# Optimization experiments

Measured on AMD Instinct MI355X. Metric: run time of the kernel, lower is better.

Reference implementation:

```python
"""One inference step of a 4-layer hybrid streaming encoder trunk (interleaved Mamba-2 SSD / short gated conv).

Layer i uses token mixer (i mod 2): even layers use a Mamba-2 SSD mixer, odd layers use an LFM2-style short gated
convolution mixer. Every mixer branch carries its own SiLU gate path, so there is no separate channel mixer. Each
layer is h = h + mixer(RMSNorm(h)), and one final RMSNorm follows the stack. 16 learned meta tokens are prepended to
the new streams (group i) and dropped from y_prompt. Every mixer is per-frame causal, which also satisfies chunk-causality.

Inputs:
  x_prompt       (BATCH, SEQ, D_MODEL)            first frames of new streams
  x_sample       (DEC_BATCH, DEC_SEQ, D_MODEL)    next frames of running streams
  state_ssm      (N_SSD, DEC_BATCH, N_HEADS, HEAD_DIM, D_STATE)   SSD recurrent states
  state_ssd_conv (N_SSD, DEC_BATCH, SSD_CONV-1, CONV_DIM)         last pre-conv x/B/C rows
  state_sc_conv  (N_SC, DEC_BATCH, SC_CONV-1, SC_WIDTH)           last conv-input rows (C * v)
  followed by the weights (see setup_inputs).
Returns the tuple
  (y_prompt (BATCH, SEQ, D_MODEL), y_sample (DEC_BATCH, DEC_SEQ, D_MODEL),
   new_state_ssm_prompt (N_SSD, BATCH, N_HEADS, HEAD_DIM, D_STATE),
   new_state_ssd_conv_prompt (N_SSD, BATCH, SSD_CONV-1, CONV_DIM),
   new_state_sc_conv_prompt (N_SC, BATCH, SC_CONV-1, SC_WIDTH),
   new_state_ssm_sample (N_SSD, DEC_BATCH, N_HEADS, HEAD_DIM, D_STATE),
   new_state_ssd_conv_sample (N_SSD, DEC_BATCH, SSD_CONV-1, CONV_DIM),
   new_state_sc_conv_sample (N_SC, DEC_BATCH, SC_CONV-1, SC_WIDTH))
"""
import jax, jax.numpy as jnp
from jax import lax
import numpy as np

D_MODEL = 4096
BATCH = 4
SEQ = 4096
DEPTH = 4
DEC_BATCH = 8
DEC_SEQ = 16

CHUNK = 64
N_META = 16
SSD_EXPAND = 2
D_INNER = SSD_EXPAND * D_MODEL
HEAD_DIM = 64
N_HEADS = D_INNER // HEAD_DIM
N_GROUPS = 8
HEADS_PER_GROUP = N_HEADS // N_GROUPS
D_STATE = 128
SSD_CONV = 4
CONV_DIM = D_INNER + 2 * N_GROUPS * D_STATE
SSD_PROJ = 2 * D_INNER + 2 * N_GROUPS * D_STATE + N_HEADS
SC_WIDTH = D_MODEL
SC_CONV = 3
SC_PROJ = 4 * SC_WIDTH
N_SSD = (DEPTH + 1) // 2
N_SC = DEPTH // 2
EPS = 1e-5
DT_MIN = 1e-3
DT_MAX = 1e-1


def rmsnorm(x, w):
    xf = x.astype(jnp.float32)
    y = xf * lax.rsqrt(jnp.mean(xf * xf, axis=-1, keepdims=True) + EPS)
    return (y * w.astype(jnp.float32)).astype(x.dtype)


def causal_dwconv(u, buf, w):
    K = w.shape[0]
    L = u.shape[1]
    full = jnp.concatenate([buf.astype(u.dtype), u], axis=1)
    out = full[:, 0:L] * w[0]
    for k in range(1, K):
        out = out + full[:, k:k + L] * w[k]
    return out, full[:, L:]


def ssd_scan(xdt, a, bm, cm, h0):
    b, L = a.shape[:2]
    nc = L // CHUNK

    def to_chunks(t):
        return jnp.moveaxis(t.reshape((b, nc, CHUNK) + t.shape[2:]), 1, 0)

    causal = jnp.tril(jnp.ones((CHUNK, CHUNK), dtype=bool))[:, :, None, None]

    def step(h, inp):
        xc, ac, bc, cc = inp
        a_cs = jnp.cumsum(ac, axis=1)
        seg = a_cs[:, :, None] - a_cs[:, None, :]
        decay = jnp.exp(jnp.where(causal, seg, -jnp.inf))
        cb = jnp.einsum('btgn,bsgn->btsg', cc, bc)
        y = jnp.einsum('btsg,btsgh,bsghp->btghp', cb, decay, xc)
        y = y + jnp.einsum('btgn,bghpn->btghp', cc, h) * jnp.exp(a_cs)[..., None]
        to_end = jnp.exp(a_cs[:, -1:] - a_cs)
        h = h * jnp.exp(a_cs[:, -1])[..., None, None] + jnp.einsum('bsgn,bsgh,bsghp->bghpn', bc, to_end, xc)
        return h, y

    h, ys = lax.scan(step, h0, (to_chunks(xdt), to_chunks(a), to_chunks(bm), to_chunks(cm)))
    y = jnp.moveaxis(ys, 0, 1).reshape(xdt.shape)
    return y, h


def ssd_mixer(u, conv_buf, h0, w_in, conv_w, conv_b, dt_bias, a_log, d_skip, norm_w, w_out):
    b, L, _ = u.shape
    f32 = jnp.float32
    proj = u @ w_in
    z, xbc, dt_raw = jnp.split(proj, [D_INNER, D_INNER + CONV_DIM], axis=-1)
    xbc, new_buf = causal_dwconv(xbc, conv_buf, conv_w)
    xbc = jax.nn.silu(xbc + conv_b)
    xs, bm, cm = jnp.split(xbc, [D_INNER, D_INNER + N_GROUPS * D_STATE], axis=-1)
    xs = xs.astype(f32).reshape(b, L, N_GROUPS, HEADS_PER_GROUP, HEAD_DIM)
    bm = bm.astype(f32).reshape(b, L, N_GROUPS, D_STATE)
    cm = cm.astype(f32).reshape(b, L, N_GROUPS, D_STATE)
    dt = jax.nn.softplus(dt_raw.astype(f32) + dt_bias.astype(f32)).reshape(b, L, N_GROUPS, HEADS_PER_GROUP)
    A = -jnp.exp(a_log.astype(f32)).reshape(N_GROUPS, HEADS_PER_GROUP)
    pad = (-L) % CHUNK
    def padf(t):
        return jnp.pad(t, [(0, 0), (pad, 0)] + [(0, 0)] * (t.ndim - 2))
    h0g = h0.astype(f32).reshape(b, N_GROUPS, HEADS_PER_GROUP, HEAD_DIM, D_STATE)
    y, h = ssd_scan(padf(xs * dt[..., None]), padf(dt * A), padf(bm), padf(cm), h0g)
    y = y[:, pad:] + xs * d_skip.astype(f32).reshape(N_GROUPS, HEADS_PER_GROUP, 1)
    y = y.reshape(b, L, N_GROUPS, D_INNER // N_GROUPS) * jax.nn.silu(z.astype(f32)).reshape(b, L, N_GROUPS, D_INNER // N_GROUPS)
    y = y * lax.rsqrt(jnp.mean(y * y, axis=-1, keepdims=True) + EPS)
    y = (y.reshape(b, L, D_INNER) * norm_w.astype(f32)).astype(u.dtype)
    h = h.reshape(b, N_HEADS, HEAD_DIM, D_STATE).astype(u.dtype)
    return y @ w_out, new_buf, h


def shortconv_mixer(u, conv_buf, w_in, conv_w, w_out):
    g, bgate, cgate, v = jnp.split(u @ w_in, 4, axis=-1)
    cv, new_buf = causal_dwconv(cgate * v, conv_buf, conv_w)
    y = jax.nn.silu(g) * bgate * cv
    return y @ w_out, new_buf


def trunk(h, ssm_states, ssd_bufs, sc_bufs, ln_w, ssd_w_in, ssd_conv_w, ssd_conv_b, ssd_dt_bias,
          ssd_a_log, ssd_d_skip, ssd_norm_w, ssd_w_out, sc_w_in, sc_conv_w, sc_w_out, final_norm_w):
    new_ssm, new_ssd_buf, new_sc_buf = [], [], []
    for i in range(DEPTH):
        j = i // 2
        u = rmsnorm(h, ln_w[i])
        if i % 2 == 0:
            out, buf, st = ssd_mixer(u, ssd_bufs[j], ssm_states[j], ssd_w_in[j], ssd_conv_w[j], ssd_conv_b[j],
                                     ssd_dt_bias[j], ssd_a_log[j], ssd_d_skip[j], ssd_norm_w[j], ssd_w_out[j])
            new_ssm.append(st)
            new_ssd_buf.append(buf)
        else:
            out, buf = shortconv_mixer(u, sc_bufs[j], sc_w_in[j], sc_conv_w[j], sc_w_out[j])
            new_sc_buf.append(buf)
        h = h + out
    y = rmsnorm(h, final_norm_w)
    return y, jnp.stack(new_ssm), jnp.stack(new_ssd_buf), jnp.stack(new_sc_buf)


def setup_inputs(seed: int = 0) -> dict:
    key = jax.random.key(seed)
    ks = jax.random.split(key, 24)
    f32 = jnp.float32
    nrm = lambda k, s, sc: jax.random.normal(k, s, f32) * sc
    dt0 = jnp.exp(jax.random.uniform(ks[10], (N_SSD, N_HEADS), f32, np.log(DT_MIN), np.log(DT_MAX)))
    return {
        'x_prompt': nrm(ks[0], (BATCH, SEQ, D_MODEL), 1.0),
        'x_sample': nrm(ks[1], (DEC_BATCH, DEC_SEQ, D_MODEL), 1.0),
        'state_ssm': nrm(ks[2], (N_SSD, DEC_BATCH, N_HEADS, HEAD_DIM, D_STATE), 0.1),
        'state_ssd_conv': nrm(ks[3], (N_SSD, DEC_BATCH, SSD_CONV - 1, CONV_DIM), 1.0),
        'state_sc_conv': nrm(ks[4], (N_SC, DEC_BATCH, SC_CONV - 1, SC_WIDTH), 1.0),
        'meta_tokens': nrm(ks[5], (N_META, D_MODEL), 1.0),
        'ln_w': 1.0 + nrm(ks[6], (DEPTH, D_MODEL), 0.02),
        'ssd_w_in': nrm(ks[7], (N_SSD, D_MODEL, SSD_PROJ), D_MODEL ** -0.5),
        'ssd_conv_w': nrm(ks[8], (N_SSD, SSD_CONV, CONV_DIM), SSD_CONV ** -0.5),
        'ssd_conv_b': nrm(ks[9], (N_SSD, CONV_DIM), 0.02),
        'ssd_dt_bias': dt0 + jnp.log(-jnp.expm1(-dt0)),
        'ssd_a_log': jnp.log(jax.random.uniform(ks[11], (N_SSD, N_HEADS), f32, 1.0, 16.0)),
        'ssd_d_skip': 1.0 + nrm(ks[12], (N_SSD, N_HEADS), 0.1),
        'ssd_norm_w': 1.0 + nrm(ks[13], (N_SSD, D_INNER), 0.02),
        'ssd_w_out': nrm(ks[14], (N_SSD, D_INNER, D_MODEL), D_INNER ** -0.5),
        'sc_w_in': nrm(ks[15], (N_SC, D_MODEL, SC_PROJ), D_MODEL ** -0.5),
        'sc_conv_w': nrm(ks[16], (N_SC, SC_CONV, SC_WIDTH), SC_CONV ** -0.5),
        'sc_w_out': nrm(ks[17], (N_SC, SC_WIDTH, D_MODEL), SC_WIDTH ** -0.5),
        'final_norm_w': 1.0 + nrm(ks[18], (D_MODEL,), 0.02),
    }


def reference(x_prompt, x_sample, state_ssm, state_ssd_conv, state_sc_conv, meta_tokens, ln_w, ssd_w_in,
              ssd_conv_w, ssd_conv_b, ssd_dt_bias, ssd_a_log, ssd_d_skip, ssd_norm_w, ssd_w_out,
              sc_w_in, sc_conv_w, sc_w_out, final_norm_w):
    weights = (ln_w, ssd_w_in, ssd_conv_w, ssd_conv_b, ssd_dt_bias, ssd_a_log, ssd_d_skip, ssd_norm_w,
               ssd_w_out, sc_w_in, sc_conv_w, sc_w_out, final_norm_w)
    dt = x_prompt.dtype
    b = x_prompt.shape[0]
    meta = jnp.broadcast_to(meta_tokens.astype(dt)[None], (b, N_META, D_MODEL))
    h_p = jnp.concatenate([meta, x_prompt], axis=1)
    ssm0 = jnp.zeros((N_SSD, b, N_HEADS, HEAD_DIM, D_STATE), dt)
    ssdbuf0 = jnp.zeros((N_SSD, b, SSD_CONV - 1, CONV_DIM), dt)
    scbuf0 = jnp.zeros((N_SC, b, SC_CONV - 1, SC_WIDTH), dt)
    y_p, ssm_p, ssdbuf_p, scbuf_p = trunk(h_p, ssm0, ssdbuf0, scbuf0, *weights)
    y_prompt = y_p[:, N_META:]
    y_sample, ssm_s, ssdbuf_s, scbuf_s = trunk(x_sample, state_ssm, state_ssd_conv, state_sc_conv, *weights)
    return (y_prompt, y_sample, ssm_p, ssdbuf_p, scbuf_p, ssm_s, ssdbuf_s, scbuf_s)
```

## Files before the change

### kernel.hip

```cpp
#include <hip/hip_runtime.h>
#include <cstdio>
#include <cstdint>

#ifndef MK_N_LAUNCHES
#define MK_N_LAUNCHES 1
#endif

namespace pg8 {
#define PG8_LAS __attribute__((address_space(3)))
typedef unsigned short bf16_t;
typedef short bf16x8 __attribute__((ext_vector_type(8)));
typedef float f32x4 __attribute__((ext_vector_type(4)));
typedef unsigned u32x4 __attribute__((ext_vector_type(4)));
constexpr int M_MAIN_PANELS = 64;
constexpr int BM = 256, BK = 64, HALF = 128, HTB = HALF * BK * 2  , STAGE_BYTES = 8 * HTB, NXCD = 8, WGM = 8;

__host__ __device__ __forceinline__ int lds_byte(int r, int c) { const int st = (r >> 4) * 2 + (c >> 5), rr = r & 15, cc = c & 31, ob = rr * 64 + cc * 2; return st * 1024 + (ob ^ (((ob >> 9) & 1) << 5)); }
__host__ __device__ __forceinline__ void stage_rc(int b, int& R, int& C) { const int st = b / 1024, sb = b % 1024, swz = sb ^ (((sb >> 9) & 1) << 5); R = (st >> 1) * 16 + swz / 64; C = (st & 1) * 32 + (swz % 64) / 2; }
__host__ __device__ __forceinline__ int perm32(int rho) { const int n = rho >> 4, i = rho & 15; return 8 * (i >> 2) + 4 * n + (i & 3); }

struct Unit { int pm, pn, kt0, nkt; };
struct Gemm { const bf16_t* A; const bf16_t* Bt; int M, N, K; };

struct StaticOrder {
    int nM, nN, nwg, G, c, nktf, wgm;
    __host__ __device__ void init(int M, int N, int K, int G_, int c_) { nM = M / BM; nN = N / BM; nwg = nM * nN; G = G_; c = c_; nktf = K / BK; wgm = WGM; }
    __host__ __device__ __forceinline__ void main_unit(int L, Unit& u) const {
        int wgid = L; { const int q = nwg / NXCD, r = nwg % NXCD, xcd = wgid % NXCD, off = wgid / NXCD; wgid = (xcd < r ? xcd * (q + 1) : r * (q + 1) + (xcd - r) * q) + off; }
        const int nig = wgm * nN, ngrp = (nM / wgm) > 0 ? (nM / wgm) : 1; int gid = wgid / nig; gid = gid < ngrp ? gid : ngrp - 1;
        const int fm = gid * wgm, gsz = (gid == ngrp - 1) ? (nM - fm) : wgm, w = wgid - gid * nig;
        u.pm = fm + (w % gsz); u.pn = w / gsz; u.kt0 = 0; u.nkt = nktf;
    }
    __host__ __device__ __forceinline__ bool next(int i, Unit& u) const {
        const long L = (long)i * G + c; if (L >= nwg) return false;
        main_unit((int)L, u); return true;
    }
    __device__ __forceinline__ void a_ready(const Unit&) const {}
    __device__ __forceinline__ void done(const Unit&) const {}
    __device__ __forceinline__ unsigned fetch(int) const { return 0u; }
    __device__ __forceinline__ void commit(int, unsigned) const {}
    __device__ __forceinline__ bool resolve(int i, Unit& u) const { return next(i, u); }
};
struct TailSplitOrder : StaticOrder {
    int KS;
    __host__ __device__ __forceinline__ bool next(int i, Unit& u) const {
        const long L = (long)i * G + c; const bool is_main = L < nwg; const long mi = L - nwg;
        if (!is_main && mi >= (long)nN * KS) return false;
        Unit a; main_unit(is_main ? (int)L : 0, a);
        const int mn = nktf / KS, mpn = (int)(mi / KS), mks = (int)(mi % KS);
        u.pm = is_main ? a.pm : nM; u.pn = is_main ? a.pn : mpn; u.kt0 = is_main ? 0 : mks * mn; u.nkt = is_main ? nktf : mn;
        return true;
    }
    __device__ __forceinline__ bool resolve(int i, Unit& u) const { return next(i, u); }
};

struct DynOrder : TailSplitOrder {
    unsigned* ctr; PG8_LAS unsigned* slot; bool dyn;
    __device__ __forceinline__ void setup(unsigned* ctr_, PG8_LAS unsigned* slot_) { ctr = ctr_; slot = slot_; dyn = (G % 8 == 0) && G >= 8; }
    __device__ __forceinline__ bool entry(int k, Unit& u) const {
        const int x = c & 7; const int nmain = (nwg - x + 7) / 8; const bool is_main = k < nmain; const long mi = (long)(k - nmain) * 8 + x;
        if (!is_main && (KS == 0 || mi >= (long)nN * KS)) return false;
        Unit a; main_unit(is_main ? k * 8 + x : 0, a);
        const int ks_ = KS ? KS : 1, mn = nktf / ks_, mpn = (int)(mi / ks_), mks = (int)(mi % ks_);
        u.pm = is_main ? a.pm : nM; u.pn = is_main ? a.pn : mpn; u.kt0 = is_main ? 0 : mks * mn; u.nkt = is_main ? nktf : mn;
        return true;
    }
    __device__ __forceinline__ bool next(int i, Unit& u) const { return dyn ? entry(c >> 3, u) : TailSplitOrder::next(i, u); }
    __device__ __forceinline__ unsigned fetch(int) const { unsigned k = 0u; if (dyn && threadIdx.x == 0) k = (unsigned)(G >> 3) + __hip_atomic_fetch_add(ctr + 64 * (c & 7), 1u, __ATOMIC_RELAXED, __HIP_MEMORY_SCOPE_AGENT); return k; }
    __device__ __forceinline__ void commit(int ui, unsigned k) const { if (dyn && threadIdx.x == 0) slot[(ui + 1) & 1] = k; }
    __device__ __forceinline__ bool resolve(int i, Unit& u) const { if (!dyn) return TailSplitOrder::next(i, u); const int k = __builtin_amdgcn_readfirstlane((int)slot[i & 1]); return entry(k, u); }
};

__device__ __forceinline__ unsigned cvt_pk_bf16(float lo, float hi) { unsigned r; asm volatile("v_cvt_pk_bf16_f32 %0, %1, %2" : "=v"(r) : "v"(lo), "v"(hi)); return r; }

struct EpiSsdIn {
    static constexpr bool PERM = true, AFTER_DRAIN = false, KSCALE = false;
    bf16_t* Z; bf16_t* XBC; float* DTRAW; const float* RSTD;
    __device__ __forceinline__ void operator()(const f32x4 (&acc)[2][2][4][2], const Unit& u, int wr, int wc, int fr, int fq) const {
        const int row0 = u.pm * BM + wr * 64 + fr;
        if (u.pn < 32) {
            const int col0 = u.pn * BM + wc * 32 + 8 * fq;
            float rsv[2][4];
#pragma unroll
            for (int ai = 0; ai < 2; ++ai)
#pragma unroll
                for (int m = 0; m < 4; ++m) rsv[ai][m] = RSTD[row0 + ai * HALF + m * 16];
#pragma unroll
            for (int ai = 0; ai < 2; ++ai)
#pragma unroll
                for (int m = 0; m < 4; ++m) { bf16_t* rowp = Z + (size_t)(row0 + ai * HALF + m * 16) * 8192 + col0; const float rs = rsv[ai][m];
#pragma unroll
                    for (int bj = 0; bj < 2; ++bj) { float g[8];
#pragma unroll
                        for (int e = 0; e < 8; ++e) { const float x = acc[ai][bj][m][e >> 2][e & 3] * rs; g[e] = x * __builtin_amdgcn_rcpf(1.f + __builtin_amdgcn_exp2f(-1.44269504f * x)); }
                        u32x4 w; w.x = cvt_pk_bf16(g[0], g[1]); w.y = cvt_pk_bf16(g[2], g[3]); w.z = cvt_pk_bf16(g[4], g[5]); w.w = cvt_pk_bf16(g[6], g[7]);
                        *(u32x4*)(rowp + bj * HALF) = w; } }
        } else if (u.pn < 72) {
            const int col0 = (u.pn - 32) * BM + wc * 32 + 8 * fq;
#pragma unroll
            for (int ai = 0; ai < 2; ++ai)
#pragma unroll
                for (int m = 0; m < 4; ++m) { bf16_t* rowp = XBC + (size_t)(row0 + ai * HALF + m * 16) * 10240 + col0;
#pragma unroll
                    for (int bj = 0; bj < 2; ++bj) { const f32x4 v0 = acc[ai][bj][m][0], v1 = acc[ai][bj][m][1];
                        u32x4 w; w.x = cvt_pk_bf16(v0[0], v0[1]); w.y = cvt_pk_bf16(v0[2], v0[3]); w.z = cvt_pk_bf16(v1[0], v1[1]); w.w = cvt_pk_bf16(v1[2], v1[3]);
                        *(u32x4*)(rowp + bj * HALF) = w; } }
        } else {
            const int col0 = wc * 32 + 8 * fq;
#pragma unroll
            for (int ai = 0; ai < 2; ++ai)
#pragma unroll
                for (int m = 0; m < 4; ++m) { float* rowp = DTRAW + (size_t)(row0 + ai * HALF + m * 16) * 128 + col0;
                    *(f32x4*)(rowp) = acc[ai][0][m][0]; *(f32x4*)(rowp + 4) = acc[ai][0][m][1]; }
        }
    }
};
struct EpiBf16Plain {
    static constexpr bool PERM = true, AFTER_DRAIN = false, KSCALE = false;
    bf16_t* O; int ldc;
    __device__ __forceinline__ void operator()(const f32x4 (&acc)[2][2][4][2], const Unit& u, int wr, int wc, int fr, int fq) const {
        const int row0 = u.pm * BM + wr * 64 + fr, col0 = u.pn * BM + wc * 32 + 8 * fq;
#pragma unroll
        for (int ai = 0; ai < 2; ++ai)
#pragma unroll
            for (int m = 0; m < 4; ++m) { bf16_t* rowp = O + (size_t)(row0 + ai * HALF + m * 16) * ldc + col0;
#pragma unroll
                for (int bj = 0; bj < 2; ++bj) { const f32x4 v0 = acc[ai][bj][m][0], v1 = acc[ai][bj][m][1];
                    u32x4 w; w.x = cvt_pk_bf16(v0[0], v0[1]); w.y = cvt_pk_bf16(v0[2], v0[3]); w.z = cvt_pk_bf16(v1[0], v1[1]); w.w = cvt_pk_bf16(v1[2], v1[3]);
                    *(u32x4*)(rowp + bj * HALF) = w; } }
    }
};
struct EpiScIn {
    static constexpr bool PERM = true, AFTER_DRAIN = false, KSCALE = false;
    bf16_t* GC; const float* RSTD; float* SLAB;
    __device__ __forceinline__ void operator()(const f32x4 (&acc)[2][2][4][2], const Unit& u, int wr, int wc, int fr, int fq) const {
        const int j0 = u.pn * 64 + wc * 16 + fq * 4;
        if (u.pm >= M_MAIN_PANELS) {
            float* sl = SLAB + (size_t)(u.kt0 / u.nkt) * (256 * 16384) + (size_t)(wr * 64 + fr) * 16384 + j0;
#pragma unroll
            for (int ai = 0; ai < 2; ++ai)
#pragma unroll
                for (int m = 0; m < 4; ++m) { float* p = sl + (size_t)(ai * HALF + m * 16) * 16384;
                    *(f32x4*)(p) = acc[ai][0][m][0]; *(f32x4*)(p + 4096) = acc[ai][0][m][1]; *(f32x4*)(p + 8192) = acc[ai][1][m][0]; *(f32x4*)(p + 12288) = acc[ai][1][m][1]; }
            return;
        }
        const int row0 = u.pm * BM + wr * 64 + fr;
        float rsv[2][4];
#pragma unroll
        for (int ai = 0; ai < 2; ++ai)
#pragma unroll
            for (int m = 0; m < 4; ++m) rsv[ai][m] = RSTD[row0 + ai * HALF + m * 16];
#pragma unroll
        for (int ai = 0; ai < 2; ++ai)
#pragma unroll
            for (int m = 0; m < 4; ++m) { const int row = row0 + ai * HALF + m * 16; const float rs = rsv[ai][m], rs2 = rs * rs;
                const f32x4 g = acc[ai][0][m][0], b = acc[ai][0][m][1], c = acc[ai][1][m][0], v = acc[ai][1][m][1]; float gb[4], cv[4];
#pragma unroll
                for (int e = 0; e < 4; ++e) { const float x = g[e] * rs; gb[e] = x * __builtin_amdgcn_rcpf(1.f + __builtin_amdgcn_exp2f(-1.44269504f * x)) * (b[e] * rs); cv[e] = c[e] * v[e] * rs2; }
                u32x4 w; w.x = cvt_pk_bf16(gb[0], gb[1]); w.y = cvt_pk_bf16(gb[2], gb[3]); w.z = cvt_pk_bf16(cv[0], cv[1]); w.w = cvt_pk_bf16(cv[2], cv[3]);
                *(u32x4*)(GC + (size_t)row * 8192 + 2 * j0) = w; }
    }
};
struct EpiNone {
    static constexpr bool PERM = true, AFTER_DRAIN = false, KSCALE = false;
    __device__ __forceinline__ void operator()(const f32x4 (&acc)[2][2][4][2], const Unit&, int, int, int, int) const {
#pragma unroll
        for (int ai = 0; ai < 2; ++ai)
#pragma unroll
            for (int bj = 0; bj < 2; ++bj)
#pragma unroll
                for (int m = 0; m < 4; ++m) { asm volatile("" :: "v"(acc[ai][bj][m][0]), "v"(acc[ai][bj][m][1])); }
    }
};
__device__ __forceinline__ void kscale_prep(const float* CG, const Unit& u, PG8_LAS float* tbl) {
    int tid = threadIdx.x; asm volatile("" : "+v"(tid));
    if (tid < 256) { const float* p = CG + ((size_t)u.pm * BM + tid) * 8; const f32x4 a = *(const f32x4*)p, b = *(const f32x4*)(p + 4);
        f32x4 ra, rb; ra[0] = b[3]; ra[1] = a[0] * __builtin_amdgcn_rcpf(a[1]); ra[2] = a[1] * __builtin_amdgcn_rcpf(a[2]); ra[3] = a[2] * __builtin_amdgcn_rcpf(a[3]);
        rb[0] = a[3] * __builtin_amdgcn_rcpf(b[0]); rb[1] = b[0] * __builtin_amdgcn_rcpf(b[1]); rb[2] = b[1] * __builtin_amdgcn_rcpf(b[2]); rb[3] = b[2] * __builtin_amdgcn_rcpf(b[3]);
        *(PG8_LAS f32x4*)(tbl + tid * 8) = ra; *(PG8_LAS f32x4*)(tbl + tid * 8 + 4) = rb; }
}
__device__ __forceinline__ void kscale_step(f32x4 (&acc)[2][2][4][2], const PG8_LAS float* tbl, int g, int, int) {
    int tz = threadIdx.x; asm volatile("" : "+v"(tz)); const int wr = tz >> 8, fr = tz & 15;
#pragma unroll
    for (int ai = 0; ai < 2; ++ai)
#pragma unroll
        for (int m = 0; m < 4; ++m) { const int r = ai * HALF + wr * 64 + m * 16 + fr; const float ratio = tbl[r * 8 + g];
#pragma unroll
            for (int bj = 0; bj < 2; ++bj)
#pragma unroll
                for (int n = 0; n < 2; ++n) acc[ai][bj][m][n] = acc[ai][bj][m][n] * ratio; }
}
struct EpiResid {
    static constexpr bool PERM = true, AFTER_DRAIN = false, KSCALE = false;
    bf16_t* H; float* SSQ; float* SLAB;
    __device__ __forceinline__ void operator()(const f32x4 (&acc)[2][2][4][2], const Unit& u, int wr, int wc, int fr, int fq) const {
        const int row0 = u.pm * BM + wr * 64 + fr, col0 = u.pn * BM + wc * 32 + 8 * fq;
        if (u.pm >= M_MAIN_PANELS) {
            float* sl = SLAB + (size_t)(u.kt0 / u.nkt) * (256 * 4096) + (size_t)(wr * 64 + fr) * 4096 + col0;
#pragma unroll
            for (int ai = 0; ai < 2; ++ai)
#pragma unroll
                for (int m = 0; m < 4; ++m)
#pragma unroll
                    for (int bj = 0; bj < 2; ++bj) { float* p = sl + (size_t)(ai * HALF + m * 16) * 4096 + bj * HALF; *(f32x4*)p = acc[ai][bj][m][0]; *(f32x4*)(p + 4) = acc[ai][bj][m][1]; }
            return;
        }
        const unsigned off0 = ((unsigned)row0 * 4096u + (unsigned)col0) * 2u;
        const char* hb = (const char*)H;
#pragma unroll
        for (int ai = 0; ai < 2; ++ai) {
            u32x4 old[4][2];
#pragma unroll
            for (int m = 0; m < 4; ++m)
#pragma unroll
                for (int bj = 0; bj < 2; ++bj) old[m][bj] = *(const u32x4*)(hb + (off0 + (unsigned)((ai * HALF + m * 16) * 4096 + bj * HALF) * 2u));
#pragma unroll
            for (int m = 0; m < 4; ++m) { const int row = row0 + ai * HALF + m * 16; float ss = 0.f;
#pragma unroll
                for (int bj = 0; bj < 2; ++bj) { const u32x4 o = old[m][bj];
                    f32x4 v0 = acc[ai][bj][m][0], v1 = acc[ai][bj][m][1];
                    v0[0] += __uint_as_float(o.x << 16); v0[1] += __uint_as_float(o.x & 0xffff0000u); v0[2] += __uint_as_float(o.y << 16); v0[3] += __uint_as_float(o.y & 0xffff0000u);
                    v1[0] += __uint_as_float(o.z << 16); v1[1] += __uint_as_float(o.z & 0xffff0000u); v1[2] += __uint_as_float(o.w << 16); v1[3] += __uint_as_float(o.w & 0xffff0000u);
                    ss += (v0[0] * v0[0] + v0[1] * v0[1]) + (v0[2] * v0[2] + v0[3] * v0[3]) + (v1[0] * v1[0] + v1[1] * v1[1]) + (v1[2] * v1[2] + v1[3] * v1[3]);
                    u32x4 w; w.x = cvt_pk_bf16(v0[0], v0[1]); w.y = cvt_pk_bf16(v0[2], v0[3]); w.z = cvt_pk_bf16(v1[0], v1[1]); w.w = cvt_pk_bf16(v1[2], v1[3]);
                    *(u32x4*)((char*)H + (off0 + (unsigned)((ai * HALF + m * 16) * 4096 + bj * HALF) * 2u)) = w; }
                ss += __shfl_xor(ss, 16); ss += __shfl_xor(ss, 32);
                if (fq == 0) SSQ[(size_t)row * 64 + u.pn * 4 + wc] = ss; }
        }
    }
};

struct EpiResidN {
    static constexpr bool PERM = true, AFTER_DRAIN = false, KSCALE = true;
    EpiResid R; const float* CG;
    __device__ __forceinline__ void prep(const Unit& u, PG8_LAS float* tbl) const { kscale_prep(CG, u, tbl); }
    __device__ __forceinline__ void operator()(f32x4 (&acc)[2][2][4][2], const Unit& u, int, int, int, int, const PG8_LAS float* tbl) const {
        int tz = threadIdx.x; asm volatile("" : "+v"(tz)); const int wid = tz >> 6, lane = tz & 63, wr = wid >> 2, wc = wid & 3, fr = lane & 15, fq = lane >> 4;
        const int g = (u.pm >= M_MAIN_PANELS) ? (u.kt0 >> 4) : 7;
#pragma unroll
        for (int ai = 0; ai < 2; ++ai)
#pragma unroll
            for (int m = 0; m < 4; ++m) { const PG8_LAS float* tr = tbl + (ai * HALF + wr * 64 + m * 16 + fr) * 8; float c = tr[0];
                for (int k = 7; k > g; --k) c *= tr[k];
#pragma unroll
                for (int bj = 0; bj < 2; ++bj)
#pragma unroll
                    for (int n = 0; n < 2; ++n) acc[ai][bj][m][n] = acc[ai][bj][m][n] * c; }
        R(acc, u, wr, wc, fr, fq);
    }
};

template <class Epi, class Sched, bool ALIGN_EPI = false, bool SP2 = false>
__device__ __forceinline__ void gemm_phase(PG8_LAS unsigned char* lds, const Gemm g, const Sched& S, const Epi& E) {
    const int tid = threadIdx.x, wid = __builtin_amdgcn_readfirstlane(tid >> 6), lane = tid & 63, wr = wid >> 2, wc = wid & 3, fr = lane & 15, fq = lane >> 4;
    const int K = g.K;
    unsigned voffA, voffB;
    { int R, C; stage_rc(tid * 16, R, C); const int Rb = Epi::PERM ? ((R & ~31) + perm32(R & 31)) : R; voffA = (unsigned)(R * K + C) * 2u; voffB = (unsigned)(Rb * K + C) * 2u; }
    const size_t rstep = (size_t)64 * K * 2;
    const size_t kstep = (size_t)(BK * 2);
    const size_t hstep = (size_t)HALF * K * 2;
    const size_t tstep = 2 * hstep;
    const unsigned ldsw = (unsigned)wid * 1024u;
    const int aoff = lds_byte(wr * 64 + fr, fq * 8), boff = lds_byte(wc * 32 + fr, fq * 8);
#define PG8_SA(b, h) (((b) * 2 + (h)) * HTB)
#define PG8_SB(b, h) ((4 + (b) * 2 + (h)) * HTB)
#define PG8_STAGE(bufoff, gbase, voff) do { _Pragma("unroll") for (int _i = 0; _i < 2; ++_i) \
        __builtin_amdgcn_global_load_lds((const unsigned*)((const char*)(gbase) + (size_t)_i * rstep + (voff)), (PG8_LAS unsigned*)(lds + (bufoff) + ldsw + _i * 8192), 16, 0, 0); } while (0)
#define PG8_LDA(dst, b, h) do { _Pragma("unroll") for (int m = 0; m < 4; ++m) _Pragma("unroll") for (int k = 0; k < 2; ++k) dst[m][k] = *(const PG8_LAS bf16x8*)(lds + PG8_SA(b, h) + aoff + m * 2048 + k * 1024); } while (0)
#define PG8_LDB(dst, b, h) do { _Pragma("unroll") for (int n = 0; n < 2; ++n) _Pragma("unroll") for (int k = 0; k < 2; ++k) dst[n][k] = *(const PG8_LAS bf16x8*)(lds + PG8_SB(b, h) + boff + n * 2048 + k * 1024); } while (0)
#define PG8_MMA(ai, bj, At, Bt) do { __builtin_amdgcn_s_setprio(1); _Pragma("unroll") for (int m = 0; m < 4; ++m) _Pragma("unroll") for (int n = 0; n < 2; ++n) _Pragma("unroll") for (int k = 0; k < 2; ++k) \
        acc[ai][bj][m][n] = __builtin_amdgcn_mfma_f32_16x16x32_bf16(Bt[n][k], At[m][k], acc[ai][bj][m][n], 0, 0, 0); __builtin_amdgcn_s_setprio(0); } while (0)
#define PG8_WAIT_V(n) asm volatile("s_waitcnt vmcnt(" #n ")" ::: "memory")
#define PG8_WAIT_L(n) asm volatile("s_waitcnt lgkmcnt(" #n ")" ::: "memory")
#define PG8_BAR __builtin_amdgcn_s_barrier()
#define PG8_SCHED __builtin_amdgcn_sched_barrier(0)
    Unit cur, nxt; int ui = 0;
    if (!S.next(0, cur)) return;
    PG8_LAS float* const ktbl = (PG8_LAS float*)(lds + STAGE_BYTES);
    f32x4 acc[2][2][4][2];
#pragma unroll
    for (int a = 0; a < 2; ++a)
#pragma unroll
        for (int b = 0; b < 2; ++b)
#pragma unroll
            for (int m = 0; m < 4; ++m)
#pragma unroll
                for (int n = 0; n < 2; ++n) acc[a][b][m][n] = (f32x4){0.f, 0.f, 0.f, 0.f};
    bf16x8 At[4][2], B0[2][2], B1[2][2];
    const char* cA = (const char*)g.A + (size_t)cur.pm * tstep + (size_t)cur.kt0 * kstep; const char* cB = (const char*)g.Bt + (size_t)cur.pn * tstep + (size_t)cur.kt0 * kstep;
    S.a_ready(cur);
    if constexpr (Epi::KSCALE) E.prep(cur, ktbl);
    if constexpr (SP2) {
        PG8_STAGE(PG8_SB(0, 0), cB, voffB); PG8_STAGE(PG8_SB(0, 1), cB + hstep, voffB); PG8_STAGE(PG8_SA(0, 0), cA, voffA); PG8_STAGE(PG8_SA(0, 1), cA + hstep, voffA);
        if (wr == 1) PG8_BAR;
        PG8_WAIT_V(2); PG8_BAR;
        PG8_STAGE(PG8_SB(1, 0), cB + kstep, voffB); PG8_STAGE(PG8_SA(1, 0), cA + kstep, voffA); PG8_STAGE(PG8_SB(1, 1), cB + hstep + kstep, voffB);
        PG8_WAIT_V(6); PG8_BAR;
    } else {
        PG8_STAGE(PG8_SB(0, 0), cB, voffB); PG8_STAGE(PG8_SA(0, 0), cA, voffA); PG8_STAGE(PG8_SB(0, 1), cB + hstep, voffB); PG8_STAGE(PG8_SA(0, 1), cA + hstep, voffA);
        if (wr == 1) PG8_BAR;
        PG8_WAIT_V(4); PG8_BAR;
        PG8_STAGE(PG8_SB(1, 0), cB + kstep, voffB); PG8_STAGE(PG8_SA(1, 0), cA + kstep, voffA); PG8_STAGE(PG8_SB(1, 1), cB + hstep + kstep, voffB);
        PG8_WAIT_V(6); PG8_BAR;
    }
    for (;;) {
        const unsigned kclaim = S.fetch(ui);
        bool has_next = false; const char* nA = cA; const char* nB = cB;
        const int nt = cur.nkt;
        for (int t = 0; t < nt; t += 2) {
            const bool last = (t == nt - 2);
            if (t == (nt > 4 ? 2 : 0)) S.commit(ui, kclaim);
            if (last) { has_next = S.resolve(ui + 1, nxt);
                if (has_next) { nA = (const char*)g.A + (size_t)nxt.pm * tstep + (size_t)nxt.kt0 * kstep; nB = (const char*)g.Bt + (size_t)nxt.pn * tstep + (size_t)nxt.kt0 * kstep; } }
            const char* a1 = cA + (size_t)(t + 1) * kstep;
            const char* a2 = last ? nA : cA + (size_t)(t + 2) * kstep; const char* b2 = last ? nB : cB + (size_t)(t + 2) * kstep;
            const char* a3 = a2 + kstep; const char* b3 = b2 + kstep;
            if (last && has_next) S.a_ready(nxt);
            if constexpr (Epi::KSCALE) { const int kt = cur.kt0 + t; if (t > 0 && (kt & 15) == 0) kscale_step(acc, ktbl + (ui & 1) * 2048, kt >> 4, wr, fr); }
            if constexpr (SP2) {
            PG8_LDB(B0, 0, 0); PG8_LDB(B1, 0, 1); PG8_SCHED; PG8_LDA(At, 0, 0); PG8_STAGE(PG8_SA(1, 1), a1 + hstep, voffA);
            PG8_WAIT_V(8); PG8_WAIT_L(0); PG8_BAR; PG8_MMA(0, 0, At, B0); PG8_MMA(0, 1, At, B1); PG8_BAR; PG8_SCHED;
            PG8_LDA(At, 0, 1); PG8_STAGE(PG8_SB(0, 0), b2, voffB); PG8_STAGE(PG8_SB(0, 1), b2 + hstep, voffB); PG8_STAGE(PG8_SA(0, 0), a2, voffA);
            PG8_WAIT_V(8); PG8_WAIT_L(0); PG8_BAR; PG8_MMA(1, 0, At, B0); PG8_MMA(1, 1, At, B1); PG8_BAR; PG8_SCHED;
            PG8_LDB(B0, 1, 0); PG8_LDB(B1, 1, 1); PG8_SCHED; PG8_LDA(At, 1, 0); PG8_STAGE(PG8_SA(0, 1), a2 + hstep, voffA);
            PG8_WAIT_V(8); PG8_WAIT_L(0); PG8_BAR; PG8_MMA(0, 0, At, B0); PG8_MMA(0, 1, At, B1); PG8_BAR; PG8_SCHED;
            PG8_LDA(At, 1, 1); PG8_STAGE(PG8_SB(1, 0), b3, voffB); PG8_STAGE(PG8_SB(1, 1), b3 + hstep, voffB); PG8_STAGE(PG8_SA(1, 0), a3, voffA);
            PG8_WAIT_V(8); PG8_WAIT_L(0); PG8_BAR; PG8_MMA(1, 0, At, B0); PG8_MMA(1, 1, At, B1); PG8_BAR; PG8_SCHED;
            } else {
            PG8_LDB(B0, 0, 0); PG8_SCHED; PG8_LDA(At, 0, 0); PG8_STAGE(PG8_SA(1, 1), a1 + hstep, voffA);
            PG8_WAIT_L(8); PG8_BAR; PG8_WAIT_L(0); PG8_MMA(0, 0, At, B0); PG8_BAR; PG8_SCHED;
            PG8_LDB(B1, 0, 1); PG8_STAGE(PG8_SB(0, 0), b2, voffB);
            PG8_BAR; PG8_WAIT_L(0); PG8_MMA(0, 1, At, B1); PG8_BAR;
            PG8_LDA(At, 0, 1); PG8_STAGE(PG8_SA(0, 0), a2, voffA);
            PG8_BAR; PG8_WAIT_L(0); PG8_MMA(1, 0, At, B0); PG8_BAR; PG8_SCHED;
            PG8_STAGE(PG8_SB(0, 1), b2 + hstep, voffB);
            PG8_WAIT_V(6); PG8_BAR; PG8_MMA(1, 1, At, B1); PG8_BAR;
            PG8_LDB(B0, 1, 0); PG8_SCHED; PG8_LDA(At, 1, 0); PG8_STAGE(PG8_SA(0, 1), a2 + hstep, voffA);
            PG8_WAIT_L(8); PG8_BAR; PG8_WAIT_L(0); PG8_MMA(0, 0, At, B0); PG8_BAR; PG8_SCHED;
            PG8_LDB(B1, 1, 1); PG8_STAGE(PG8_SB(1, 0), b3, voffB);
            PG8_BAR; PG8_WAIT_L(0); PG8_MMA(0, 1, At, B1); PG8_BAR;
            PG8_LDA(At, 1, 1); PG8_STAGE(PG8_SA(1, 0), a3, voffA);
            PG8_BAR; PG8_WAIT_L(0); PG8_MMA(1, 0, At, B0); PG8_BAR; PG8_SCHED;
            PG8_STAGE(PG8_SB(1, 1), b3 + hstep, voffB);
            PG8_WAIT_V(6); PG8_BAR; PG8_MMA(1, 1, At, B1); PG8_BAR;
            }
        }
        if constexpr (ALIGN_EPI) { if (wr == 0) PG8_BAR; }
        if constexpr (Epi::KSCALE) { E(acc, cur, wr, wc, fr, fq, ktbl + (ui & 1) * 2048); if (has_next) E.prep(nxt, ktbl + ((ui + 1) & 1) * 2048); }
        else E(acc, cur, wr, wc, fr, fq);
        S.done(cur);
        if (!has_next) break;
#pragma unroll
        for (int a = 0; a < 2; ++a)
#pragma unroll
            for (int b = 0; b < 2; ++b)
#pragma unroll
                for (int m = 0; m < 4; ++m)
#pragma unroll
                    for (int n = 0; n < 2; ++n) acc[a][b][m][n] = (f32x4){0.f, 0.f, 0.f, 0.f};
        cur = nxt; cA = nA; cB = nB; ++ui;
        if constexpr (ALIGN_EPI) { if (wr == 1) PG8_BAR; }
    }
    PG8_WAIT_V(0);
    if constexpr (!ALIGN_EPI) { if (wr == 0) PG8_BAR; }
    PG8_BAR;
#undef PG8_SA
#undef PG8_SB
#undef PG8_STAGE
#undef PG8_LDA
#undef PG8_LDB
#undef PG8_MMA
#undef PG8_WAIT_V
#undef PG8_WAIT_L
#undef PG8_BAR
#undef PG8_SCHED
}
}

constexpr int D = 4096, DI = 8192, NH = 128, HD = 64, NG = 8, DS = 128, CONVD = 10240;
constexpr int SSD_PROJ = 18560, SSD_PROJ_PAD = 18688, SC_PROJ = 16384;
constexpr int NB = 4, SEQ = 4096, NMETA = 16, NSB = 8, LS = 16;
constexpr int ROW_META = 16384, ROW_SAMPLE = 16448, M_REAL = 16576, M_PAD = 16640, M_MAIN = 16384;
#ifndef G2_WGM
#define G2_WGM 2
#endif
constexpr int NSEG = 1036;
constexpr float EPS = 1e-5f;
constexpr int NWAVES = 8;

constexpr size_t MiB = 1u << 20;
constexpr size_t WS_CTL = 0, CTL_ZERO_BYTES = 1 * MiB;
constexpr size_t SZ_W_SSD_IN1 = (size_t)SSD_PROJ_PAD * D * 2, SZ_W_SSD_OUT1 = (size_t)D * DI * 2, SZ_W_SC_IN1 = (size_t)SC_PROJ * D * 2, SZ_W_SC_OUT1 = (size_t)D * D * 2;
constexpr size_t WS_W_SSD_IN = 1 * MiB;
constexpr size_t WS_W_SSD_OUT = WS_W_SSD_IN + 2 * SZ_W_SSD_IN1;
constexpr size_t WS_W_SC_IN = WS_W_SSD_OUT + 2 * SZ_W_SSD_OUT1;
constexpr size_t WS_W_SC_OUT = WS_W_SC_IN + 2 * SZ_W_SC_IN1;
constexpr size_t WS_H = WS_W_SC_OUT + 2 * SZ_W_SC_OUT1;
constexpr size_t WS_SSQ = WS_H + (size_t)M_PAD * D * 2;
constexpr size_t WS_PROJ = WS_SSQ + (size_t)M_PAD * 64 * 4;
constexpr size_t SZ_Z = (size_t)M_PAD * DI * 2, SZ_XBC = (size_t)M_PAD * CONVD * 2, SZ_DT = (size_t)M_PAD * NH * 4;
constexpr size_t WS_Z = WS_PROJ, WS_XBC = WS_Z + SZ_Z, WS_DTRAW = WS_XBC + SZ_XBC;
constexpr size_t WS_GC = WS_PROJ;
constexpr size_t WS_XACT = WS_DTRAW + SZ_DT;
constexpr size_t WS_YN = WS_XACT;
constexpr size_t WS_DT = WS_XACT + SZ_XBC;
constexpr size_t WS_Y = WS_DT + SZ_DT;
constexpr size_t WS_YSQ = WS_Y + SZ_Z;
constexpr size_t WS_RSTD = WS_YSQ + 4 * SZ_DT;
constexpr size_t WS_SLAB = WS_RSTD + (size_t)M_PAD * 4;
constexpr size_t WS_CG = WS_SLAB + (size_t)16 * 256 * 4096 * 4;
constexpr size_t WS_END = WS_CG + (size_t)M_PAD * 8 * 4;
static_assert((size_t)M_PAD * SC_PROJ * 2 <= SZ_Z + SZ_XBC + SZ_DT, "SC projection overlays the SSD projection region");
static_assert(WS_END % 256 == 0 && WS_XACT % 256 == 0 && WS_Y % 256 == 0, "alignment");
constexpr int CW_BAR = 4096;

constexpr size_t O_YP = 0, O_YS = O_YP + (size_t)NB * SEQ * D, O_SSM_P = O_YS + (size_t)NSB * LS * D, O_CONV_P = O_SSM_P + (size_t)2 * NB * NH * HD * DS,
                 O_SC_P = O_CONV_P + (size_t)2 * NB * 3 * CONVD, O_SSM_S = O_SC_P + (size_t)2 * NB * 2 * D, O_CONV_S = O_SSM_S + (size_t)2 * NSB * NH * HD * DS,
                 O_SC_S = O_CONV_S + (size_t)2 * NSB * 3 * CONVD, O_END = O_SC_S + (size_t)2 * NSB * 2 * D;

constexpr int RING_OFF = 0, RING_BYTES = 131072;
constexpr int LDS_BYTES = 163840;
constexpr int SMALL_OFF = 147456;
constexpr int LDSCTL_OFF = LDS_BYTES - 512, MISC_OFF = LDSCTL_OFF + 320;

#define GAS __attribute__((address_space(1)))
#define LAS __attribute__((address_space(3)))
typedef unsigned short bf16;
typedef unsigned v4u __attribute__((ext_vector_type(4)));
typedef unsigned v2u __attribute__((ext_vector_type(2)));
typedef float f32x4 __attribute__((ext_vector_type(4)));
typedef float f32x2 __attribute__((ext_vector_type(2)));
typedef GAS unsigned gu32;
#define RLX_AGENT __ATOMIC_RELAXED, __HIP_MEMORY_SCOPE_AGENT
#define LDS_WAIT() asm volatile("s_waitcnt lgkmcnt(0)" ::: "memory")
#define VM_WAIT() asm volatile("s_waitcnt vmcnt(0)" ::: "memory")
__device__ __forceinline__ unsigned pk2(float lo, float hi) { return pg8::cvt_pk_bf16(lo, hi); }
__device__ __forceinline__ float bflo(unsigned u) { return __uint_as_float(u << 16); }
__device__ __forceinline__ float bfhi(unsigned u) { return __uint_as_float(u & 0xffff0000u); }
__device__ __forceinline__ void unpack8(const v4u w, float (&f)[8]) { f[0] = bflo(w.x); f[1] = bfhi(w.x); f[2] = bflo(w.y); f[3] = bfhi(w.y); f[4] = bflo(w.z); f[5] = bfhi(w.z); f[6] = bflo(w.w); f[7] = bfhi(w.w); }
__device__ __forceinline__ v4u pack8(const float (&f)[8]) { v4u o; o.x = pk2(f[0], f[1]); o.y = pk2(f[2], f[3]); o.z = pk2(f[4], f[5]); o.w = pk2(f[6], f[7]); return o; }
__device__ __forceinline__ float silu_f(float x) { return x * __builtin_amdgcn_rcpf(1.f + __expf(-x)); }
__device__ __forceinline__ float softplus_f(float x) { return fmaxf(x, 0.f) + log1pf(__expf(-fabsf(x))); }

#define XB_TMO      128
#define XB_XCNT(j)  (256  + 64 * (j))
#define XB_XSUB(j)  (1280 + 64 * (j))
#define XB_XGEN(j)  (2304 + 64 * (j))
#define XB_TOP      3328
#define XB_TOPGEN   3392
#define XCD_BAR_WORDS 3456
#define XB_SPIN_CAP (1u << 18)
__device__ __forceinline__ unsigned xb_ld(unsigned* p)              { return __hip_atomic_load(p, __ATOMIC_RELAXED, __HIP_MEMORY_SCOPE_AGENT); }
__device__ __forceinline__ unsigned xb_add(unsigned* p, unsigned v) { return __hip_atomic_fetch_add(p, v, __ATOMIC_RELAXED, __HIP_MEMORY_SCOPE_AGENT); }
__device__ __forceinline__ unsigned xb_xcc_id() { return (unsigned)__builtin_amdgcn_s_getreg((3 << 11) | 20) & 0xFu; }
#define XB_SPIN(cond, bar) do { unsigned _sp = 0; while (cond) { __builtin_amdgcn_s_sleep(1); \
    if ((++_sp & 255u) == 0u) { if (xb_ld(&(bar)[XB_TMO])) break; if (_sp > XB_SPIN_CAP) { atomicAdd(&(bar)[XB_TMO], 1u); break; } } } } while (0)
struct XcdBarrier { unsigned* bar; unsigned x; volatile LAS unsigned* st; };
__device__ __forceinline__ XcdBarrier xcd_barrier_post(unsigned* bar, volatile LAS unsigned* st) {
    XcdBarrier b; b.bar = bar; b.x = xb_xcc_id(); b.st = st;
    if (threadIdx.x == 0) (void)xb_add(&bar[XB_XCNT(b.x)], 1u);
    return b;
}
__device__ __forceinline__ void xcd_barrier_complete(unsigned* bar, unsigned x, unsigned& nloc, unsigned& nx) {
    const unsigned G = gridDim.x * gridDim.y * gridDim.z;
    unsigned sum, cnt, mine, sp = 0u;
    for (;;) {
        sum = 0u; cnt = 0u; mine = 0u;
#pragma unroll
        for (unsigned j = 0; j < 16; ++j) { const unsigned c = xb_ld(&bar[XB_XCNT(j)]); sum += c; cnt += (c > 0u) ? 1u : 0u; mine = (j == x) ? c : mine; }
        if (sum == G) break;
        __builtin_amdgcn_s_sleep(1);
        if ((++sp & 255u) == 0u) { if (xb_ld(&bar[XB_TMO])) break; if (sp > XB_SPIN_CAP) { atomicAdd(&bar[XB_TMO], 1u); break; } }
    }
    nloc = mine > 0u ? mine : 1u; nx = cnt > 0u ? cnt : 1u;
}
__device__ __forceinline__ void xcd_barrier(const XcdBarrier& b) {
    asm volatile("s_waitcnt vmcnt(0)" ::: "memory");
    __syncthreads();
    if (threadIdx.x == 0) {
        unsigned* bar = b.bar;
        __builtin_amdgcn_s_waitcnt(0);
        unsigned nloc = b.st[0], nx = b.st[1];
        if (nloc == 0u) { xcd_barrier_complete(bar, b.x, nloc, nx); b.st[0] = nloc; b.st[1] = nx; }
        const unsigned old = xb_add(&bar[XB_XSUB(b.x)], 1u);
        const unsigned gen = old / nloc;
        if (old + 1u == (gen + 1u) * nloc) {
            __builtin_amdgcn_fence(__ATOMIC_RELEASE, "agent");
            asm volatile("s_waitcnt vmcnt(0)" ::: "memory");
            const unsigned og = xb_add(&bar[XB_TOP], 1u);
            const unsigned tg = og / nx;
            if (og + 1u == (tg + 1u) * nx) xb_add(&bar[XB_TOPGEN], 1u);
            else XB_SPIN(xb_ld(&bar[XB_TOPGEN]) == tg, bar);
            __builtin_amdgcn_fence(__ATOMIC_ACQUIRE, "agent");
            xb_add(&bar[XB_XGEN(b.x)], 1u);
            asm volatile("s_waitcnt vmcnt(0)" ::: "memory");
        } else {
            XB_SPIN(xb_ld(&bar[XB_XGEN(b.x)]) == gen, bar);
            __builtin_amdgcn_fence(__ATOMIC_ACQUIRE, "agent");
            asm volatile("s_waitcnt vmcnt(0)" ::: "memory");
        }
    }
    __syncthreads();
}

struct Args { const float* in[19]; float* out; unsigned char* ws; int ph_lo, ph_hi; };
struct Frame {
    LAS unsigned char* lds;
    int tid, lane, wave, vcu, G;
    GAS unsigned char* ws; GAS float* out;
};
template <class T> __device__ __forceinline__ GAS T* uni(T* p) { const unsigned long long v = (unsigned long long)p; const unsigned lo = __builtin_amdgcn_readfirstlane((unsigned)v), hi = __builtin_amdgcn_readfirstlane((unsigned)(v >> 32)); return (GAS T*)(((unsigned long long)hi << 32) | lo); }
__device__ __forceinline__ float wave_sum(float v) {
#pragma unroll
    for (int o = 1; o < 64; o <<= 1) v += __shfl_xor(v, o);
    return v;
}

__host__ __device__ __forceinline__ int sc_in_row(int wcol) { const int type = wcol >> 12, j = wcol & 4095, pn = j >> 6, jj = j & 63; return 256 * pn + 128 * (type >> 1) + 32 * (jj >> 4) + 8 * ((jj >> 2) & 3) + 4 * (type & 1) + (jj & 3); }
template <int SCPERM>
__device__ __forceinline__ void p0_transpose_item(const float* W, int K, int N, const float* ksc, bf16* WT, LAS float* scr, int item, int lane) {
    const int nblk = N / 32, kb = item / nblk, nb = item % nblk, k0 = 64 * kb, n0 = 32 * nb;
#pragma unroll 8
    for (int i = 0; i < 32; ++i) { const int kk = 2 * i + (lane >> 5); scr[kk * 33 + (lane & 31)] = __builtin_nontemporal_load(W + (size_t)(k0 + kk) * N + n0 + (lane & 31)) * ksc[k0 + kk]; }
    LDS_WAIT(); asm volatile("" ::: "memory");
    const int c = lane & 7;
#pragma unroll
    for (int j = 0; j < 4; ++j) { const int n = (lane >> 3) + 8 * j; const LAS float* s = scr + (8 * c) * 33 + n;
        v4u o; o.x = pk2(s[0 * 33], s[1 * 33]); o.y = pk2(s[2 * 33], s[3 * 33]); o.z = pk2(s[4 * 33], s[5 * 33]); o.w = pk2(s[6 * 33], s[7 * 33]);
        const int drow = SCPERM ? sc_in_row(n0 + n) : (n0 + n);
        __builtin_nontemporal_store(o, (v4u*)(WT + (size_t)drow * K + k0 + 8 * c)); }
    LDS_WAIT(); asm volatile("" ::: "memory");
}
constexpr int I_A = (D / 64) * (SSD_PROJ / 32), I_B = (DI / 64) * (D / 32), I_C = (D / 64) * (SC_PROJ / 32), I_D = (D / 64) * (D / 32), I_L = I_A + I_B + I_C + I_D;
constexpr int LATE0_BEGIN = I_L, LATE0_COUNT = 26000;
constexpr int LATE1_BEGIN = I_L + I_A, LATE1_COUNT = 26000;
static_assert(LATE0_COUNT <= I_A && LATE1_COUNT <= I_B + I_C, "late ranges");
__device__ __forceinline__ void p0_item(Frame& F, const Args& A, LAS float* scr, int it) {
    const int j = it / I_L; int r = it % I_L;
    if (r < I_A) { p0_transpose_item<0>(A.in[7] + (size_t)j * D * SSD_PROJ, D, SSD_PROJ, A.in[6] + (size_t)(2 * j) * D, (bf16*)(F.ws + WS_W_SSD_IN + j * SZ_W_SSD_IN1), scr, r, F.lane); return; } r -= I_A;
    if (r < I_B) { p0_transpose_item<0>(A.in[14] + (size_t)j * DI * D, DI, D, A.in[13] + (size_t)j * DI, (bf16*)(F.ws + WS_W_SSD_OUT + j * SZ_W_SSD_OUT1), scr, r, F.lane); return; } r -= I_B;
    if (r < I_C) { p0_transpose_item<1>(A.in[15] + (size_t)j * D * SC_PROJ, D, SC_PROJ, A.in[6] + (size_t)(2 * j + 1) * D, (bf16*)(F.ws + WS_W_SC_IN + j * SZ_W_SC_IN1), scr, r, F.lane); return; } r -= I_C;
    { const float* W = A.in[17] + (size_t)j * D * D; bf16* WT = (bf16*)(F.ws + WS_W_SC_OUT + j * SZ_W_SC_OUT1);
      const int nblk = D / 32, kb = r / nblk, nb = r % nblk, k0 = 64 * kb, n0 = 32 * nb; const int lane = F.lane;
#pragma unroll 8
      for (int i = 0; i < 32; ++i) { const int kk = 2 * i + (lane >> 5); scr[kk * 33 + (lane & 31)] = __builtin_nontemporal_load(W + (size_t)(k0 + kk) * D + n0 + (lane & 31)); }
      LDS_WAIT(); asm volatile("" ::: "memory");
      const int c = lane & 7;
#pragma unroll
      for (int jj = 0; jj < 4; ++jj) { const int n = (lane >> 3) + 8 * jj; const LAS float* s = scr + (8 * c) * 33 + n;
          v4u o; o.x = pk2(s[0 * 33], s[1 * 33]); o.y = pk2(s[2 * 33], s[3 * 33]); o.z = pk2(s[4 * 33], s[5 * 33]); o.w = pk2(s[6 * 33], s[7 * 33]);
          __builtin_nontemporal_store(o, (v4u*)(WT + (size_t)(n0 + n) * D + k0 + 8 * c)); }
      LDS_WAIT(); asm volatile("" ::: "memory"); }
}
__device__ __forceinline__ void late_convert(Frame& F, const Args& A, int begin, int count) {
    constexpr int NWG1 = (M_PAD / 256) * (SSD_PROJ_PAD / 256);
    const int rem = NWG1 % F.G, c = (int)blockIdx.x;
    LAS float* scr = (LAS float*)(F.lds + RING_OFF + F.wave * 16384);
    if (rem == 0) { const int gw = F.vcu * NWAVES + F.wave; for (int it = gw; it < count; it += F.G * NWAVES) p0_item(F, A, scr, begin + it); return; }
    if (c < rem) return;
    const int rank = (c - rem) * NWAVES + F.wave, nw = (F.G - rem) * NWAVES;
    for (int it = rank; it < count; it += nw) p0_item(F, A, scr, begin + it);
}
__device__ __forceinline__ void p0_prologue(Frame& F, const Args& A) {
    LAS float* scr = (LAS float*)(F.lds + RING_OFF + F.wave * 16384);
    const int gw = F.vcu * NWAVES + F.wave, NGW = F.G * NWAVES;
    constexpr int N_EARLY = 2 * I_L - LATE0_COUNT - LATE1_COUNT;
    for (int e = gw; e < N_EARLY; e += NGW) {
        int it = e; if (it >= LATE0_BEGIN) it += LATE0_COUNT; if (it >= LATE1_BEGIN) it += LATE1_COUNT;
        p0_item(F, A, scr, it);
    }
    { const size_t gt = (size_t)F.vcu * 512 + F.tid, GT = (size_t)F.G * 512;
      for (size_t i = gt; i < (size_t)2 * 128 * D / 8; i += GT) { const size_t j = i / (128 * D / 8), o = i % (128 * D / 8);
          *(v4u*)(F.ws + WS_W_SSD_IN + j * SZ_W_SSD_IN1 + (size_t)SSD_PROJ * D * 2 + o * 16) = (v4u){0u, 0u, 0u, 0u}; } }
    bf16* H = (bf16*)(F.ws + WS_H); float* SSQ = (float*)(F.ws + WS_SSQ);
    for (int m = gw; m < M_PAD; m += NGW) {
        const float* src = nullptr;
        if (m < ROW_META) src = A.in[0] + (size_t)m * D;
        else if (m < ROW_SAMPLE) src = A.in[5] + (size_t)((m - ROW_META) & 15) * D;
        else if (m < M_REAL) src = A.in[1] + (size_t)(m - ROW_SAMPLE) * D;
        float s = 0.f;
        f32x4 xa[8], xb[8];
#pragma unroll
        for (int jj = 0; jj < 8; ++jj) {
            if (src) { xa[jj] = __builtin_nontemporal_load((const f32x4*)(src + 8 * (64 * jj + F.lane))); xb[jj] = __builtin_nontemporal_load((const f32x4*)(src + 8 * (64 * jj + F.lane) + 4)); }
            else { xa[jj] = (f32x4){0.f, 0.f, 0.f, 0.f}; xb[jj] = xa[jj]; } }
#pragma unroll
        for (int jj = 0; jj < 8; ++jj) {
            const float f[8] = {xa[jj][0], xa[jj][1], xa[jj][2], xa[jj][3], xb[jj][0], xb[jj][1], xb[jj][2], xb[jj][3]};
#pragma unroll
            for (int e = 0; e < 8; ++e) s += f[e] * f[e];
            *(v4u*)(H + (size_t)m * D + 8 * (64 * jj + F.lane)) = pack8(f);
        }
        s = wave_sum(s);
        SSQ[(size_t)m * 64 + F.lane] = (F.lane == 0) ? s : 0.f;
        if (F.lane == 0) ((float*)(F.ws + WS_RSTD))[m] = rsqrtf(s * (1.f / D) + EPS);
    }
}

struct Seg { int row0, b, k, is_sample, is_last; };
__device__ __forceinline__ Seg seg_decode(int seg) {
    Seg s;
    if (seg < NB * 257) { s.b = seg / 257; s.k = seg % 257; s.is_sample = 0; s.is_last = (s.k == 256);
        s.row0 = (s.k == 0) ? ROW_META + 16 * s.b : s.b * SEQ + 16 * (s.k - 1); }
    else { s.b = seg - NB * 257; s.k = -1; s.is_sample = 1; s.is_last = 1; s.row0 = ROW_SAMPLE + 16 * s.b; }
    return s;
}
__device__ __forceinline__ int seg_halo(const Seg& s, int d) {
    if (s.is_sample || s.k == 0) return -1;
    if (s.k == 1) return ROW_META + 16 * s.b + 16 - d;
    return s.row0 - d;
}
__device__ __forceinline__ float row_rstd8(const float* SSQ, int row, int sub) {
    float s = 0.f;
    if (row >= 0) { const f32x4 a = *(const f32x4*)(SSQ + (size_t)row * 64 + sub * 8), b = *(const f32x4*)(SSQ + (size_t)row * 64 + sub * 8 + 4);
        s = (a[0] + a[1]) + (a[2] + a[3]) + (b[0] + b[1]) + (b[2] + b[3]); }
    s += __shfl_xor(s, 1); s += __shfl_xor(s, 2); s += __shfl_xor(s, 4);
    return row >= 0 ? rsqrtf(s * (1.f / D) + EPS) : 0.f;
}

__device__ __forceinline__ void ssd_conv_phase(Frame& F, const Args& A, int j) {
    const GAS unsigned char* XBCb = F.ws + WS_XBC; GAS unsigned char* XACTb = F.ws + WS_XACT;
    const float* DTRAW = (const float*)(F.ws + WS_DTRAW); float* DT = (float*)(F.ws + WS_DT); const float* RSTD = (const float*)(F.ws + WS_RSTD);
    const float* cw = A.in[8] + (size_t)j * 4 * CONVD; const float* cb = A.in[9] + (size_t)j * CONVD; const float* dtb = A.in[10] + (size_t)j * NH;
    const float* st_in = A.in[3] + (size_t)j * NSB * 3 * CONVD;
    const int NHW = 2 * F.G, hw = 2 * F.vcu + (F.wave >> 2), tl = F.tid & 255;
    const int hpart = hw % 5, rank = hw / 5, nranks = (NHW - hpart + 4) / 5;
    const int c0 = hpart * 2048 + tl * 8; const unsigned voff = (unsigned)c0 * 2u;
#define XBC_ROW(r) (__builtin_nontemporal_load((const GAS v4u*)(XBCb + (size_t)(r) * (CONVD * 2) + voff)))
    float w[4][8], bias[8];
#pragma unroll
    for (int k = 0; k < 4; ++k) { const f32x4 a = *(const f32x4*)(cw + (size_t)k * CONVD + c0), b = *(const f32x4*)(cw + (size_t)k * CONVD + c0 + 4);
        w[k][0] = a[0]; w[k][1] = a[1]; w[k][2] = a[2]; w[k][3] = a[3]; w[k][4] = b[0]; w[k][5] = b[1]; w[k][6] = b[2]; w[k][7] = b[3]; }
    { const f32x4 a = *(const f32x4*)(cb + c0), b = *(const f32x4*)(cb + c0 + 4); bias[0] = a[0]; bias[1] = a[1]; bias[2] = a[2]; bias[3] = a[3]; bias[4] = b[0]; bias[5] = b[1]; bias[6] = b[2]; bias[7] = b[3]; }
    for (int seg = rank; seg < NSEG; seg += nranks) {
        const Seg s = seg_decode(seg);
        float r3[8], r2[8], r1[8];
#pragma unroll
        for (int d = 3; d >= 1; --d) {
            float (&dst)[8] = (d == 3) ? r3 : (d == 2) ? r2 : r1;
            if (s.is_sample) { const float* p = st_in + ((size_t)s.b * 3 + (3 - d)) * CONVD + c0; const f32x4 a = *(const f32x4*)p, b = *(const f32x4*)(p + 4);
                dst[0] = a[0]; dst[1] = a[1]; dst[2] = a[2]; dst[3] = a[3]; dst[4] = b[0]; dst[5] = b[1]; dst[6] = b[2]; dst[7] = b[3]; }
            else { const int hr = seg_halo(s, d);
                if (hr >= 0) { unpack8(XBC_ROW(hr), dst); const float rs = RSTD[hr];
#pragma unroll
                    for (int e = 0; e < 8; ++e) dst[e] *= rs; }
                else {
#pragma unroll
                    for (int e = 0; e < 8; ++e) dst[e] = 0.f; } }
        }
        v4u rawv[16]; float rsv[16];
#pragma unroll
        for (int i = 0; i < 16; ++i) { rawv[i] = XBC_ROW(s.row0 + i); rsv[i] = RSTD[s.row0 + i]; }
#pragma unroll
        for (int i = 0; i < 16; ++i) {
            float cur[8], o[8]; unpack8(rawv[i], cur); const float rs = rsv[i];
#pragma unroll
            for (int e = 0; e < 8; ++e) { cur[e] *= rs; const float v = __builtin_fmaf(w[3][e], cur[e], __builtin_fmaf(w[2][e], r1[e], __builtin_fmaf(w[1][e], r2[e], __builtin_fmaf(w[0][e], r3[e], bias[e])))); o[e] = silu_f(v);
                r3[e] = r2[e]; r2[e] = r1[e]; r1[e] = cur[e]; }
            *(GAS v4u*)(XACTb + (size_t)(s.row0 + i) * (CONVD * 2) + voff) = pack8(o);
        }
        if (s.is_last) {
            GAS float* ob = F.out + (s.is_sample ? O_CONV_S + ((size_t)j * NSB + s.b) * 3 * CONVD : O_CONV_P + ((size_t)j * NB + s.b) * 3 * CONVD) + c0;
            *(GAS f32x4*)(ob) = (f32x4){r3[0], r3[1], r3[2], r3[3]}; *(GAS f32x4*)(ob + 4) = (f32x4){r3[4], r3[5], r3[6], r3[7]};
            *(GAS f32x4*)(ob + CONVD) = (f32x4){r2[0], r2[1], r2[2], r2[3]}; *(GAS f32x4*)(ob + CONVD + 4) = (f32x4){r2[4], r2[5], r2[6], r2[7]};
            *(GAS f32x4*)(ob + 2 * CONVD) = (f32x4){r1[0], r1[1], r1[2], r1[3]}; *(GAS f32x4*)(ob + 2 * CONVD + 4) = (f32x4){r1[4], r1[5], r1[6], r1[7]};
        }
    }
#undef XBC_ROW
    for (size_t i = (size_t)F.vcu * 512 + F.tid; i < (size_t)M_REAL * (NH / 8); i += (size_t)F.G * 512) { const size_t row = i >> 4; const int h0 = (int)(i & 15) * 8; const float rs = RSTD[row];
        const f32x4 a = *(const f32x4*)(DTRAW + row * NH + h0), b = *(const f32x4*)(DTRAW + row * NH + h0 + 4);
        const f32x4 ba = *(const f32x4*)(dtb + h0), bb = *(const f32x4*)(dtb + h0 + 4);
        f32x4 oa, ob;
#pragma unroll
        for (int e = 0; e < 4; ++e) { oa[e] = softplus_f(a[e] * rs + ba[e]); ob[e] = softplus_f(b[e] * rs + bb[e]); }
        *(f32x4*)(DT + row * NH + h0) = oa; *(f32x4*)(DT + row * NH + h0 + 4) = ob; }
}

typedef short s16x4 __attribute__((ext_vector_type(4)));
typedef short bf16x8 __attribute__((ext_vector_type(8)));
#define MFMA16(a, b, c) __builtin_amdgcn_mfma_f32_16x16x32_bf16((a), (b), (c), 0, 0, 0)
__device__ __forceinline__ bf16x8 frag_row(const LAS unsigned char* base, int stride, int row, int kbyte) { return *(const LAS bf16x8*)(base + row * stride + kbyte); }
__device__ __forceinline__ bf16x8 frag_tr(const LAS unsigned char* base, int stride, int k0, int c0, int lane) {
    const int g = lane >> 4, i16 = lane & 15, qq = i16 >> 2, pp = i16 & 3;
    const LAS unsigned char* p = base + (k0 + 8 * g + qq) * stride + (c0 + 4 * pp) * 2;
    const s16x4 lo = __builtin_amdgcn_ds_read_tr16_b64_v4i16((LAS s16x4*)p);
    const s16x4 hi = __builtin_amdgcn_ds_read_tr16_b64_v4i16((LAS s16x4*)(p + 4 * stride));
    return __builtin_shufflevector(lo, hi, 0, 1, 2, 3, 4, 5, 6, 7);
}
__device__ __forceinline__ void ssd_scan_phase(Frame& F, const Args& A, int j) {
    constexpr int S128 = 272, S64 = 144;
    constexpr int OFF_B = 0, OFF_C = 17408, OFF_XD = 34816, OFF_XE = 53248, OFF_L = 71680, OFF_H = 90112, OFF_XD2 = 124928;
    constexpr int SM_ACS = 0, SM_EA = 128, SM_DTD = 256, SM_DTE = 384, SM_ETOT = 512, SM_V = 520, SM_U = 648, SM_STRIDE = 1040;
#define LDS_BARRIER() do { asm volatile("s_waitcnt lgkmcnt(0)" ::: "memory"); __builtin_amdgcn_s_barrier(); asm volatile("" ::: "memory"); } while (0)
    LAS unsigned char* const L = F.lds;
    LAS float* const SM = (LAS float*)(F.lds + SMALL_OFF);
    const bf16* XACT = (const bf16*)(F.ws + WS_XACT); const float* DT = (const float*)(F.ws + WS_DT); bf16* Y = (bf16*)(F.ws + WS_Y);
    const bf16* Z = (const bf16*)(F.ws + WS_Z); float* YSQ = (float*)(F.ws + WS_YSQ);
    LAS float* const PS = SM + 2 * SM_STRIDE;
    const float* a_log = A.in[11] + (size_t)j * NH; const float* d_skip = A.in[12] + (size_t)j * NH;
    const int tid = F.tid, lane = F.lane, w = F.wave, hh = w >> 2, pt = w & 3, q = lane >> 4, l16 = lane & 15;
    for (int item = F.vcu; item < (NB + NSB) * 64; item += F.G) {
        const int is_sample = item >= NB * 64, idx = is_sample ? item - NB * 64 : item, b = idx >> 6, hp = idx & 63, nblocks = is_sample ? 1 : 65;
        const int head = 2 * hp + hh, g = hp >> 3;
        const float Dh = d_skip[head];
        const int sm_h = (w == 4) ? 1 : (w == 6) ? 0 : -1;
        const int head_s = 2 * hp + (sm_h > 0 ? 1 : 0); const float A_own = -__expf(a_log[head_s]);
        f32x4 hacc[8];
        if (is_sample) { const float* sp = A.in[2] + ((((size_t)j * NSB + b) * NH + head) * HD + 16 * pt + l16) * DS + 4 * q;
#pragma unroll
            for (int n8 = 0; n8 < 8; ++n8) hacc[n8] = *(const f32x4*)(sp + 16 * n8); }
        else {
#pragma unroll
            for (int n8 = 0; n8 < 8; ++n8) hacc[n8] = (f32x4){0.f, 0.f, 0.f, 0.f}; }
        v4u pbc[4], px[2];
        int row0 = is_sample ? ROW_SAMPLE + 16 * b : ROW_META + 16 * b, nt = 16;
#define SCAN_PREFETCH(r0_, nt_) do { \
            _Pragma("unroll") for (int k_ = 0; k_ < 4; ++k_) { const int i_ = tid + 512 * k_, mat_ = i_ >> 10, r_ = (i_ >> 4) & 63, c8_ = i_ & 15; \
                pbc[k_] = (r_ < (nt_)) ? *(const v4u*)(XACT + (size_t)((r0_) + r_) * CONVD + DI + mat_ * (NG * DS) + g * DS + c8_ * 8) : (v4u){0u, 0u, 0u, 0u}; } \
            _Pragma("unroll") for (int k_ = 0; k_ < 2; ++k_) { const int i_ = tid + 512 * k_, h2_ = i_ >> 9, r_ = (i_ >> 3) & 63, c8_ = i_ & 7; \
                px[k_] = (r_ < (nt_)) ? *(const v4u*)(XACT + (size_t)((r0_) + r_) * CONVD + (2 * hp + h2_) * HD + c8_ * 8) : (v4u){0u, 0u, 0u, 0u}; } } while (0)
#define SCAN_DTLOAD(r0_, nt_) ((sm_h >= 0 && lane < (nt_)) ? DT[(size_t)((r0_) + lane) * NH + head_s] : 0.f)
#define SCAN_SMALL(dtv_, par_) do { if (sm_h >= 0) { const int hh = sm_h; LAS float* sm_ = SM + (par_) * SM_STRIDE; \
            const float dt_ = (dtv_); float acs_ = dt_ * (A_own * 1.44269504f); \
            _Pragma("unroll") for (int o_ = 1; o_ < 64; o_ <<= 1) { const float v_ = __shfl_up(acs_, o_); if (lane >= o_) acs_ += v_; } \
            const float r0_ = __shfl(acs_, 15), r1_ = __shfl(acs_, 31), r2_ = __shfl(acs_, 47), atot_ = __shfl(acs_, 63); \
            const float myr_ = lane < 16 ? r0_ : lane < 32 ? r1_ : lane < 48 ? r2_ : atot_;              \
            sm_[SM_ACS + hh * 64 + lane] = acs_; sm_[SM_EA + hh * 64 + lane] = __builtin_amdgcn_exp2f(acs_); sm_[SM_DTD + hh * 64 + lane] = dt_; sm_[SM_DTE + hh * 64 + lane] = dt_ * __builtin_amdgcn_exp2f(atot_ - acs_); \
            sm_[SM_V + hh * 64 + lane] = dt_ * __builtin_amdgcn_exp2f(myr_ - acs_); \
            sm_[SM_U + hh * 192 + lane] = __builtin_amdgcn_exp2f(fminf(acs_ - r0_, 0.f)); sm_[SM_U + hh * 192 + 64 + lane] = __builtin_amdgcn_exp2f(fminf(acs_ - r1_, 0.f)); sm_[SM_U + hh * 192 + 128 + lane] = __builtin_amdgcn_exp2f(fminf(acs_ - r2_, 0.f)); \
            if (lane == 0) sm_[SM_ETOT + hh] = __builtin_amdgcn_exp2f(atot_); } } while (0)
#define SCAN_STAGE(par_) do { const LAS float* sm_ = SM + (par_) * SM_STRIDE; \
            _Pragma("unroll") for (int k_ = 0; k_ < 4; ++k_) { const int i_ = tid + 512 * k_, mat_ = i_ >> 10, r_ = (i_ >> 4) & 63, c8_ = i_ & 15; \
                *(LAS v4u*)(L + (mat_ ? OFF_C : OFF_B) + r_ * S128 + c8_ * 16) = pbc[k_]; } \
            _Pragma("unroll") for (int k_ = 0; k_ < 2; ++k_) { const int i_ = tid + 512 * k_, h2_ = i_ >> 9, r_ = (i_ >> 3) & 63, c8_ = i_ & 7; \
                float f_[8], e_[8]; unpack8(px[k_], f_); const float se_ = sm_[SM_DTE + h2_ * 64 + r_]; \
                _Pragma("unroll") for (int e2_ = 0; e2_ < 8; ++e2_) { e_[e2_] = f_[e2_] * se_; } \
                *(LAS v4u*)(L + ((par_) ? OFF_XD2 : OFF_XD) + h2_ * 64 * S64 + r_ * S64 + c8_ * 16) = px[k_]; *(LAS v4u*)(L + OFF_XE + h2_ * 64 * S64 + r_ * S64 + c8_ * 16) = pack8(e_); } } while (0)
#define SCAN_WRITE_HS() do { _Pragma("unroll") for (int n8 = 0; n8 < 8; ++n8) { v2u hw_; hw_.x = pk2(hacc[n8][0], hacc[n8][1]); hw_.y = pk2(hacc[n8][2], hacc[n8][3]); \
            *(LAS v2u*)(L + OFF_H + hh * 64 * S128 + (16 * pt + l16) * S128 + (16 * n8 + 4 * q) * 2) = hw_; } } while (0)
        LDS_BARRIER();
        { const float dt0 = SCAN_DTLOAD(row0, nt); SCAN_PREFETCH(row0, nt); SCAN_SMALL(dt0, 0); }
        float dtA = (nblocks > 1) ? SCAN_DTLOAD(b * SEQ, 64) : 0.f;
        LDS_BARRIER();
        SCAN_STAGE(0);
        SCAN_WRITE_HS();
        int row0p = row0, ntp = nt;
        for (int blk = 0; blk < nblocks; ++blk) {
            const int par = blk & 1; const LAS float* sm = SM + par * SM_STRIDE;
            const bool has_next = blk + 1 < nblocks; const int row0n = b * SEQ + 64 * blk, ntn = 64;
            LDS_BARRIER();
            if (has_next) { SCAN_PREFETCH(row0n, ntn); }
            const float dtB = (blk + 2 < nblocks) ? SCAN_DTLOAD(b * SEQ + 64 * (blk + 1), 64) : 0.f;
            if (blk > 0 && sm_h >= 0) { const float sq = (PS[(sm_h * 4 + 0) * 64 + lane] + PS[(sm_h * 4 + 1) * 64 + lane]) + (PS[(sm_h * 4 + 2) * 64 + lane] + PS[(sm_h * 4 + 3) * 64 + lane]);
                if (lane < ntp) YSQ[(size_t)(row0p + lane) * NH + head_s] = sq; }
            v2u ez[4];
#pragma unroll
            for (int jt = 0; jt < 4; ++jt) { const int t = 16 * jt + l16; const size_t row = (size_t)(row0 + (t < nt ? t : 0));
                ez[jt] = *(const v2u*)(Z + row * DI + head * HD + 16 * pt + 4 * q); }
            { const int it_ = w >> 1, jt0 = 2 * (w & 1);
              if (it_ <= jt0 + 1) {
                  f32x4 g0 = (f32x4){0.f, 0.f, 0.f, 0.f}, g1 = g0;
                  bf16x8 ga[4], gb1[4], gb0[4];
#pragma unroll
                  for (int ks = 0; ks < 4; ++ks) { const int kb = (32 * ks + 8 * q) * 2;
                      ga[ks] = frag_row(L + OFF_B, S128, 16 * it_ + l16, kb); gb1[ks] = frag_row(L + OFF_C, S128, 16 * (jt0 + 1) + l16, kb);
                      gb0[ks] = (it_ <= jt0) ? frag_row(L + OFF_C, S128, 16 * jt0 + l16, kb) : ga[ks]; }
                  __builtin_amdgcn_sched_barrier(0);
#pragma unroll
                  for (int ks = 0; ks < 4; ++ks) { g1 = MFMA16(ga[ks], gb1[ks], g1); if (it_ <= jt0) g0 = MFMA16(ga[ks], gb0[ks], g0); }
#pragma unroll
                  for (int h2 = 0; h2 < 2; ++h2) {
#pragma unroll
                      for (int x = 0; x < 2; ++x) { const int jt = jt0 + x, t = 16 * jt + l16; const f32x4 gg = x ? g1 : g0; float v[4];
                          if (it_ > jt) { v[0] = 0.f; v[1] = 0.f; v[2] = 0.f; v[3] = 0.f; }
                          else if (it_ == jt) { const f32x4 as = *(const LAS f32x4*)(sm + SM_ACS + h2 * 64 + 16 * it_ + 4 * q), ds = *(const LAS f32x4*)(sm + SM_DTD + h2 * 64 + 16 * it_ + 4 * q); const float at = sm[SM_ACS + h2 * 64 + t];
#pragma unroll
                              for (int r = 0; r < 4; ++r) { const int s_ = 16 * it_ + 4 * q + r; v[r] = (s_ <= t) ? gg[r] * (ds[r] * __builtin_amdgcn_exp2f(at - as[r])) : 0.f; } }
                          else { const f32x4 vs = *(const LAS f32x4*)(sm + SM_V + h2 * 64 + 16 * it_ + 4 * q); const float ut = sm[SM_U + h2 * 192 + it_ * 64 + t];
#pragma unroll
                              for (int r = 0; r < 4; ++r) v[r] = gg[r] * (ut * vs[r]); }
                          if (it_ <= jt || ((it_ & 1) && it_ == jt + 1)) { v2u lw; lw.x = pk2(v[0], v[1]); lw.y = pk2(v[2], v[3]);
                              *(LAS v2u*)(L + OFF_L + h2 * 64 * S64 + t * S64 + (16 * it_ + 4 * q) * 2) = lw; } } } } }
            f32x4 yacc[4];
#pragma unroll
            for (int jt = 0; jt < 4; ++jt) yacc[jt] = (f32x4){0.f, 0.f, 0.f, 0.f};
#pragma unroll
            for (int kh = 0; kh < 2; ++kh) {
                bf16x8 ia[2], ib[2][4];
#pragma unroll
                for (int k2 = 0; k2 < 2; ++k2) { const int kb = (32 * (2 * kh + k2) + 8 * q) * 2; ia[k2] = frag_row(L + OFF_H + hh * 64 * S128, S128, 16 * pt + l16, kb);
#pragma unroll
                    for (int jt = 0; jt < 4; ++jt) ib[k2][jt] = frag_row(L + OFF_C, S128, 16 * jt + l16, kb); }
                __builtin_amdgcn_sched_barrier(0);
#pragma unroll
                for (int k2 = 0; k2 < 2; ++k2)
#pragma unroll
                    for (int jt = 0; jt < 4; ++jt) yacc[jt] = MFMA16(ia[k2], ib[k2][jt], yacc[jt]);
                __builtin_amdgcn_sched_barrier(0); }
#pragma unroll
            for (int jt = 0; jt < 4; ++jt) { const float ea = sm[SM_EA + hh * 64 + 16 * jt + l16]; yacc[jt] = yacc[jt] * ea; }
            { const float etot = sm[SM_ETOT + hh];
#pragma unroll
              for (int n8 = 0; n8 < 8; ++n8) hacc[n8] = hacc[n8] * etot;
#pragma unroll
              for (int ks = 0; ks < 2; ++ks) { bf16x8 ha[8]; const bf16x8 bb = frag_tr(L + OFF_XE + hh * 64 * S64, S64, 32 * ks, 16 * pt, lane);
#pragma unroll
                  for (int n8 = 0; n8 < 8; ++n8) ha[n8] = frag_tr(L + OFF_B, S128, 32 * ks, 16 * n8, lane);
                  __builtin_amdgcn_sched_barrier(0);
#pragma unroll
                  for (int n8 = 0; n8 < 8; ++n8) hacc[n8] = MFMA16(ha[n8], bb, hacc[n8]);
                  __builtin_amdgcn_sched_barrier(0); } }
            if (has_next) { SCAN_SMALL(dtA, par ^ 1); }
            dtA = dtB;
            LDS_BARRIER();
            { bf16x8 xa[2], lb[2][4];
#pragma unroll
              for (int ks = 0; ks < 2; ++ks) { xa[ks] = frag_tr(L + (par ? OFF_XD2 : OFF_XD) + hh * 64 * S64, S64, 32 * ks, 16 * pt, lane); const int kb = (32 * ks + 8 * q) * 2;
#pragma unroll
                  for (int jt = 0; jt < 4; ++jt) { if (ks == 1 && jt < 2) { lb[ks][jt] = xa[ks]; continue; }
                      lb[ks][jt] = frag_row(L + OFF_L + hh * 64 * S64, S64, 16 * jt + l16, kb); } }
              __builtin_amdgcn_sched_barrier(0);
#pragma unroll
              for (int ks = 0; ks < 2; ++ks)
#pragma unroll
                  for (int jt = 0; jt < 4; ++jt) { if (ks == 1 && jt < 2) continue; yacc[jt] = MFMA16(xa[ks], lb[ks][jt], yacc[jt]); } }
            SCAN_WRITE_HS();
#pragma unroll
            for (int jt = 0; jt < 4; ++jt) { const int t = 16 * jt + l16;
                const v2u xv = *(const LAS v2u*)(L + (par ? OFF_XD2 : OFF_XD) + hh * 64 * S64 + t * S64 + (16 * pt + 4 * q) * 2);
                const float o0 = (yacc[jt][0] + Dh * bflo(xv.x)) * bflo(ez[jt].x), o1 = (yacc[jt][1] + Dh * bfhi(xv.x)) * bfhi(ez[jt].x);
                const float o2 = (yacc[jt][2] + Dh * bflo(xv.y)) * bflo(ez[jt].y), o3 = (yacc[jt][3] + Dh * bfhi(xv.y)) * bfhi(ez[jt].y);
                float ss = (o0 * o0 + o1 * o1) + (o2 * o2 + o3 * o3); ss += __shfl_xor(ss, 16); ss += __shfl_xor(ss, 32);
                if (q == 0) PS[(hh * 4 + pt) * 64 + t] = ss;
                if (t < nt) { v2u ow; ow.x = pk2(o0, o1); ow.y = pk2(o2, o3);
                    *(v2u*)(Y + (size_t)(row0 + t) * DI + head * HD + 16 * pt + 4 * q) = ow; } }
            if (has_next) { SCAN_STAGE(par ^ 1); }
            row0p = row0; ntp = nt; row0 = row0n; nt = ntn;
        }
        LDS_BARRIER();
        if (sm_h >= 0) { const float sq = (PS[(sm_h * 4 + 0) * 64 + lane] + PS[(sm_h * 4 + 1) * 64 + lane]) + (PS[(sm_h * 4 + 2) * 64 + lane] + PS[(sm_h * 4 + 3) * 64 + lane]);
            if (lane < ntp) YSQ[(size_t)(row0p + lane) * NH + head_s] = sq; }
        { GAS float* op = F.out + (is_sample ? O_SSM_S + ((((size_t)j * NSB + b) * NH + head) * HD + 16 * pt + l16) * DS : O_SSM_P + ((((size_t)j * NB + b) * NH + head) * HD + 16 * pt + l16) * DS) + 4 * q;
#pragma unroll
          for (int n8 = 0; n8 < 8; ++n8) *(GAS f32x4*)(op + 16 * n8) = hacc[n8]; }
#undef SCAN_PREFETCH
#undef SCAN_DTLOAD
#undef SCAN_SMALL
#undef SCAN_STAGE
#undef SCAN_WRITE_HS
    }
}

__device__ __forceinline__ void ssd_scale_phase(Frame& F) {
    const float* YSQ = (const float*)(F.ws + WS_YSQ); float* CG = (float*)(F.ws + WS_CG);
    const int gw = F.vcu * NWAVES + F.wave, NGW = F.G * NWAVES;
    for (int m = gw; m < M_PAD; m += NGW) {
        f32x2 v = *(const f32x2*)(YSQ + (size_t)m * NH + 2 * F.lane);
        float sq = (m < M_REAL) ? v[0] + v[1] : 0.f;
        sq += __shfl_xor(sq, 1); sq += __shfl_xor(sq, 2); sq += __shfl_xor(sq, 4);
        if ((F.lane & 7) == 0) CG[(size_t)m * 8 + (F.lane >> 3)] = rsqrtf(sq * (1.f / 1024.f) + EPS);
    }
}

__device__ __forceinline__ void sc_tail_sum(const float* SLAB, int r, int type, int c0, float (&f)[8]) {
#pragma unroll
    for (int e = 0; e < 8; ++e) f[e] = 0.f;
#pragma unroll
    for (int k = 0; k < 4; ++k) { const float* p = SLAB + (size_t)k * (256 * 16384) + (size_t)r * 16384 + type * 4096 + c0; const f32x4 a = *(const f32x4*)p, b = *(const f32x4*)(p + 4);
        f[0] += a[0]; f[1] += a[1]; f[2] += a[2]; f[3] += a[3]; f[4] += b[0]; f[5] += b[1]; f[6] += b[2]; f[7] += b[3]; }
}
__device__ __forceinline__ void sc_elem_phase(Frame& F, const Args& A, int j) {
    const bf16* GC = (const bf16*)(F.ws + WS_GC); const float* SLAB = (const float*)(F.ws + WS_SLAB);
    bf16* Y = (bf16*)(F.ws + WS_Y); const float* RSTD = (const float*)(F.ws + WS_RSTD);
    const float* cw = A.in[16] + (size_t)j * 3 * D; const float* st_in = A.in[4] + (size_t)j * NSB * 2 * D;
    const bool tail_wg = (F.G > 24) && (F.vcu < 12);
    const int c0 = tail_wg ? F.wave * 512 + F.lane * 8 : F.tid * 8;
    float w[3][8];
#pragma unroll
    for (int k = 0; k < 3; ++k) { const f32x4 a = *(const f32x4*)(cw + (size_t)k * D + c0), b = *(const f32x4*)(cw + (size_t)k * D + c0 + 4);
        w[k][0] = a[0]; w[k][1] = a[1]; w[k][2] = a[2]; w[k][3] = a[3]; w[k][4] = b[0]; w[k][5] = b[1]; w[k][6] = b[2]; w[k][7] = b[3]; }
    if (tail_wg || F.G <= 24) {
        for (int t = tail_wg ? F.vcu : 0; t < 12; t += tail_wg ? 12 : 1) {
          for (int sl = tail_wg ? 0 : 0; sl < (tail_wg ? 1 : 8); ++sl) {
            const int cc = tail_wg ? c0 : sl * 512 + F.lane * 8;
            if (!tail_wg && F.wave != 0) continue;
            if (!tail_wg && F.vcu != 0) continue;
            const int seg = (t < 4) ? t * 257 : NB * 257 + (t - 4);
            const Seg s = seg_decode(seg);
            float ww[3][8];
#pragma unroll
            for (int k = 0; k < 3; ++k) { const f32x4 a = *(const f32x4*)(cw + (size_t)k * D + cc), b = *(const f32x4*)(cw + (size_t)k * D + cc + 4);
                ww[k][0] = a[0]; ww[k][1] = a[1]; ww[k][2] = a[2]; ww[k][3] = a[3]; ww[k][4] = b[0]; ww[k][5] = b[1]; ww[k][6] = b[2]; ww[k][7] = b[3]; }
            float r2[8], r1[8];
            if (s.is_sample) {
#pragma unroll
                for (int d = 2; d >= 1; --d) { float (&dst)[8] = (d == 2) ? r2 : r1; const float* p = st_in + ((size_t)s.b * 2 + (2 - d)) * D + cc; const f32x4 a = *(const f32x4*)p, b = *(const f32x4*)(p + 4);
                    dst[0] = a[0]; dst[1] = a[1]; dst[2] = a[2]; dst[3] = a[3]; dst[4] = b[0]; dst[5] = b[1]; dst[6] = b[2]; dst[7] = b[3]; } }
            else {
#pragma unroll
                for (int e = 0; e < 8; ++e) { r2[e] = 0.f; r1[e] = 0.f; } }
            for (int i = 0; i < 16; ++i) { const int row = s.row0 + i; const float rs = RSTD[row], rs2 = rs * rs;
                float gf[8], bf[8], cf[8], vf[8], o[8];
                sc_tail_sum(SLAB, row - ROW_META, 0, cc, gf); sc_tail_sum(SLAB, row - ROW_META, 1, cc, bf); sc_tail_sum(SLAB, row - ROW_META, 2, cc, cf); sc_tail_sum(SLAB, row - ROW_META, 3, cc, vf);
#pragma unroll
                for (int e = 0; e < 8; ++e) { const float cv = cf[e] * vf[e] * rs2; const float conv = ww[0][e] * r2[e] + ww[1][e] * r1[e] + ww[2][e] * cv;
                    o[e] = silu_f(gf[e] * rs) * (bf[e] * rs) * conv; r2[e] = r1[e]; r1[e] = cv; }
                *(v4u*)(Y + (size_t)row * D + cc) = pack8(o); }
            if (s.is_last) {
                GAS float* ob = F.out + O_SC_S + ((size_t)j * NSB + s.b) * 2 * D + cc;
                *(GAS f32x4*)(ob) = (f32x4){r2[0], r2[1], r2[2], r2[3]}; *(GAS f32x4*)(ob + 4) = (f32x4){r2[4], r2[5], r2[6], r2[7]};
                *(GAS f32x4*)(ob + D) = (f32x4){r1[0], r1[1], r1[2], r1[3]}; *(GAS f32x4*)(ob + D + 4) = (f32x4){r1[4], r1[5], r1[6], r1[7]}; }
          }
        }
        if (tail_wg) return;
    }
    const int nwg = tail_wg ? 0 : (F.G > 24 ? F.G - 12 : F.G), rank = (F.G > 24) ? F.vcu - 12 : F.vcu;
    for (int n = rank; n < NB * 256; n += nwg) {
        const int b = n >> 8, k = (n & 255) + 1; const int row0 = b * SEQ + 16 * (k - 1);
        float r2[8], r1[8];
#pragma unroll
        for (int d = 2; d >= 1; --d) {
            float (&dst)[8] = (d == 2) ? r2 : r1;
            const int hr = (k == 1) ? ROW_META + 16 * b + 16 - d : row0 - d;
            if (hr >= ROW_META) { float cf[8], vf[8]; sc_tail_sum(SLAB, hr - ROW_META, 2, c0, cf); sc_tail_sum(SLAB, hr - ROW_META, 3, c0, vf); const float rs = RSTD[hr], rs2 = rs * rs;
#pragma unroll
                for (int e = 0; e < 8; ++e) dst[e] = cf[e] * vf[e] * rs2; }
            else { const v4u q0 = *(const v4u*)(GC + (size_t)hr * 8192 + 2 * c0), q1 = *(const v4u*)(GC + (size_t)hr * 8192 + 2 * c0 + 8);
                dst[0] = bflo(q0.z); dst[1] = bfhi(q0.z); dst[2] = bflo(q0.w); dst[3] = bfhi(q0.w); dst[4] = bflo(q1.z); dst[5] = bfhi(q1.z); dst[6] = bflo(q1.w); dst[7] = bfhi(q1.w); }
        }
        v4u q0v[16], q1v[16];
#pragma unroll
        for (int i = 0; i < 16; ++i) { const size_t off = (size_t)(row0 + i) * D + c0; q0v[i] = __builtin_nontemporal_load((const v4u*)(GC + 2 * off)); q1v[i] = __builtin_nontemporal_load((const v4u*)(GC + 2 * off + 8)); }
#pragma unroll
        for (int i = 0; i < 16; ++i) { const size_t off = (size_t)(row0 + i) * D + c0; const v4u q0 = q0v[i], q1 = q1v[i];
            const float gb[8] = {bflo(q0.x), bfhi(q0.x), bflo(q0.y), bfhi(q0.y), bflo(q1.x), bfhi(q1.x), bflo(q1.y), bfhi(q1.y)};
            const float cv[8] = {bflo(q0.z), bfhi(q0.z), bflo(q0.w), bfhi(q0.w), bflo(q1.z), bfhi(q1.z), bflo(q1.w), bfhi(q1.w)}; float o[8];
#pragma unroll
            for (int e = 0; e < 8; ++e) { o[e] = gb[e] * __builtin_fmaf(w[2][e], cv[e], __builtin_fmaf(w[1][e], r1[e], w[0][e] * r2[e])); r2[e] = r1[e]; r1[e] = cv[e]; }
            *(v4u*)(Y + off) = pack8(o); }
        if (k == 256) {
            GAS float* ob = F.out + O_SC_P + ((size_t)j * NB + b) * 2 * D + c0;
            *(GAS f32x4*)(ob) = (f32x4){r2[0], r2[1], r2[2], r2[3]}; *(GAS f32x4*)(ob + 4) = (f32x4){r2[4], r2[5], r2[6], r2[7]};
            *(GAS f32x4*)(ob + D) = (f32x4){r1[0], r1[1], r1[2], r1[3]}; *(GAS f32x4*)(ob + D + 4) = (f32x4){r1[4], r1[5], r1[6], r1[7]}; }
    }
}

__device__ __forceinline__ void final_phase(Frame& F, const Args& A) {
    const bf16* H = (const bf16*)(F.ws + WS_H); const float* RSTD = (const float*)(F.ws + WS_RSTD); const float* fw = A.in[18];
    const int gw = F.vcu * NWAVES + F.wave, NGW = F.G * NWAVES;
    for (int mm = gw; mm < NB * SEQ + NSB * LS; mm += NGW) {
        const int m = (mm < NB * SEQ) ? mm : mm + (ROW_SAMPLE - ROW_META);
        const float rs = RSTD[m];
        GAS float* orow = F.out + (size_t)mm * D;
        v4u hv[8];
#pragma unroll
        for (int jj = 0; jj < 8; ++jj) hv[jj] = __builtin_nontemporal_load((const v4u*)(H + (size_t)m * D + 8 * (64 * jj + F.lane)));
#pragma unroll
        for (int jj = 0; jj < 8; ++jj) { const int c = 8 * (64 * jj + F.lane); float f[8]; unpack8(hv[jj], f);
            const f32x4 wa = *(const f32x4*)(fw + c), wb = *(const f32x4*)(fw + c + 4);
            __builtin_nontemporal_store((f32x4){f[0] * rs * wa[0], f[1] * rs * wa[1], f[2] * rs * wa[2], f[3] * rs * wa[3]}, (GAS f32x4*)(orow + c));
            __builtin_nontemporal_store((f32x4){f[4] * rs * wb[0], f[5] * rs * wb[1], f[6] * rs * wb[2], f[7] * rs * wb[3]}, (GAS f32x4*)(orow + c + 4)); }
    }
}

__device__ __forceinline__ void tail_fixup_phase(Frame& F) {
    bf16* H = (bf16*)(F.ws + WS_H); float* SSQ = (float*)(F.ws + WS_SSQ); const float* SLAB = (const float*)(F.ws + WS_SLAB); float* RSTD = (float*)(F.ws + WS_RSTD);
    LAS float* red = (LAS float*)(F.lds + SMALL_OFF);
    for (int r = F.vcu; r < 256; r += F.G) {
        const int row = ROW_META + r; const int c = F.tid * 8;
        float f[8]; unpack8(*(const v4u*)(H + (size_t)row * D + c), f);
#pragma unroll
        for (int k = 0; k < 16; ++k) { const float* p = SLAB + (size_t)k * (256 * 4096) + (size_t)r * 4096 + c; const f32x4 a = *(const f32x4*)p, b = *(const f32x4*)(p + 4);
            f[0] += a[0]; f[1] += a[1]; f[2] += a[2]; f[3] += a[3]; f[4] += b[0]; f[5] += b[1]; f[6] += b[2]; f[7] += b[3]; }
        float ss = 0.f;
#pragma unroll
        for (int e = 0; e < 8; ++e) ss += f[e] * f[e];
        *(v4u*)(H + (size_t)row * D + c) = pack8(f);
        ss = wave_sum(ss);
        __syncthreads();
        if (F.lane == 0) red[F.wave] = ss;
        __syncthreads();
        if (F.tid < 64) { float t = 0.f;
#pragma unroll
            for (int k = 0; k < NWAVES; ++k) t += red[k];
            SSQ[(size_t)row * 64 + F.tid] = (F.tid == 0) ? t : 0.f; if (F.tid == 0) RSTD[row] = rsqrtf(t * (1.f / D) + EPS); }
    }
    { const int gw = F.vcu * NWAVES + F.wave, NGW = F.G * NWAVES;
      for (int m = gw; m < M_MAIN; m += NGW) { const float t = wave_sum(SSQ[(size_t)m * 64 + F.lane]); if (F.lane == 0) RSTD[m] = rsqrtf(t * (1.f / D) + EPS); } }
}

enum { T_PRO = 0, T_G1 = 1, T_CONV = 2, T_SCAN = 3, T_NORM = 4, T_G2 = 5, T_FIX2 = 6, T_G3 = 7, T_SCE = 8, T_G4 = 9, T_FIX4 = 10, T_FIN = 11 };
constexpr int N_PHASES = 22;
#ifndef PROBE_TYPES
#define PROBE_TYPES 0
#endif
#define REPS(T) (((PROBE_TYPES >> (T)) & 1) ? 2 : 1)

__global__ void __launch_bounds__(NWAVES * 64, 2) trunk_fwd(Args args) {
    extern __shared__ __attribute__((aligned(16))) unsigned char lds[];
    Frame F;
    F.lds = (LAS unsigned char*)lds;
    F.tid = threadIdx.x; F.lane = F.tid & 63; F.wave = __builtin_amdgcn_readfirstlane(F.tid >> 6);
    F.G = gridDim.x; { const int bx = blockIdx.x; F.vcu = (F.G % 8 == 0) ? (bx % 8) * (F.G / 8) + bx / 8 : bx; }
    const Args& A = args;
    F.ws = uni(args.ws); F.out = uni(args.out);
    for (int u = F.tid; u < (LDS_BYTES - LDSCTL_OFF) / 4; u += NWAVES * 64) ((LAS unsigned*)(F.lds + LDSCTL_OFF))[u] = 0u;
    __syncthreads();
    XcdBarrier bar; bar.bar = (unsigned*)(F.ws + WS_CTL) + CW_BAR; bar.x = 0; bar.st = nullptr;
    const int lo = args.ph_lo, hi = args.ph_hi;
    if (hi - lo > 1) bar = xcd_barrier_post((unsigned*)(F.ws + WS_CTL) + CW_BAR, (volatile LAS unsigned*)(F.lds + MISC_OFF) + 8);
#ifndef PH_OFF
#define PH_OFF(k) 0
#endif
#define IN(k) (!PH_OFF(k) && lo <= (k) && (k) < hi)
#define SEAM(k) do { if (IN(k) && IN((k) + 1)) xcd_barrier(bar); } while (0)

    if (IN(0)) { for (int rep = 0; rep < REPS(T_PRO); ++rep) p0_prologue(F, A); } SEAM(0);

#define LAYER_PAIR(lp) do {\
        const int pb = 1 + 10 * lp;\
        if (IN(pb + 0)) {\
            pg8::Gemm g{(const pg8::bf16_t*)(F.ws + WS_H), (const pg8::bf16_t*)(F.ws + WS_W_SSD_IN + lp * SZ_W_SSD_IN1), M_PAD, SSD_PROJ_PAD, D};\
            pg8::StaticOrder S; S.init(M_PAD, SSD_PROJ_PAD, D, F.G, (int)blockIdx.x);\
            pg8::EpiSsdIn E{(pg8::bf16_t*)(F.ws + WS_Z), (pg8::bf16_t*)(F.ws + WS_XBC), (float*)(F.ws + WS_DTRAW), (const float*)(F.ws + WS_RSTD)};\
            pg8::gemm_phase<pg8::EpiSsdIn, pg8::StaticOrder, true, true>(F.lds + RING_OFF, g, S, E);\
            if (REPS(T_G1) > 1) { pg8::EpiNone E0; pg8::gemm_phase<pg8::EpiNone, pg8::StaticOrder, true, true>(F.lds + RING_OFF, g, S, E0); }\
            late_convert(F, A, lp == 0 ? LATE0_BEGIN : LATE1_BEGIN, lp == 0 ? LATE0_COUNT : LATE1_COUNT);\
        } SEAM(pb + 0);\
        if (IN(pb + 1)) { for (int rep = 0; rep < REPS(T_CONV); ++rep) ssd_conv_phase(F, A, lp); } SEAM(pb + 1);\
        if (IN(pb + 2)) { for (int rep = 0; rep < REPS(T_SCAN); ++rep) ssd_scan_phase(F, A, lp); } SEAM(pb + 2);\
        if (IN(pb + 3)) { ssd_scale_phase(F); } SEAM(pb + 3);\
        if (IN(pb + 4)) {\
            pg8::Gemm g{(const pg8::bf16_t*)(F.ws + WS_Y), (const pg8::bf16_t*)(F.ws + WS_W_SSD_OUT + lp * SZ_W_SSD_OUT1), M_MAIN, D, DI};\
            pg8::TailSplitOrder S; S.init(M_MAIN, D, DI, F.G, (int)blockIdx.x); S.KS = 16; S.wgm = G2_WGM;\
            pg8::EpiResidN E{pg8::EpiResid{(pg8::bf16_t*)(F.ws + WS_H), (float*)(F.ws + WS_SSQ), (float*)(F.ws + WS_SLAB)}, (const float*)(F.ws + WS_CG)};\
            pg8::gemm_phase<pg8::EpiResidN, pg8::TailSplitOrder, true, true>(F.lds + RING_OFF, g, S, E);\
        } SEAM(pb + 4);\
        if (IN(pb + 5)) { tail_fixup_phase(F); } SEAM(pb + 5);\
        if (IN(pb + 6)) {\
            pg8::Gemm g{(const pg8::bf16_t*)(F.ws + WS_H), (const pg8::bf16_t*)(F.ws + WS_W_SC_IN + lp * SZ_W_SC_IN1), M_MAIN, SC_PROJ, D};\
            pg8::TailSplitOrder S; S.init(M_MAIN, SC_PROJ, D, F.G, (int)blockIdx.x); S.KS = 4;\
            pg8::EpiScIn E{(pg8::bf16_t*)(F.ws + WS_GC), (const float*)(F.ws + WS_RSTD), (float*)(F.ws + WS_SLAB)};\
            if (REPS(T_G3) > 1) { pg8::EpiNone E0; pg8::gemm_phase<pg8::EpiNone, pg8::TailSplitOrder, true, true>(F.lds + RING_OFF, g, S, E0); }\
            pg8::gemm_phase<pg8::EpiScIn, pg8::TailSplitOrder, true, true>(F.lds + RING_OFF, g, S, E);\
        } SEAM(pb + 6);\
        if (IN(pb + 7)) { for (int rep = 0; rep < REPS(T_SCE); ++rep) sc_elem_phase(F, A, lp); } SEAM(pb + 7);\
        if (IN(pb + 8)) {\
            pg8::Gemm g{(const pg8::bf16_t*)(F.ws + WS_Y), (const pg8::bf16_t*)(F.ws + WS_W_SC_OUT + lp * SZ_W_SC_OUT1), M_MAIN, D, D};\
            pg8::TailSplitOrder S; S.init(M_MAIN, D, D, F.G, (int)blockIdx.x); S.KS = 16;\
            pg8::EpiResid E{(pg8::bf16_t*)(F.ws + WS_H), (float*)(F.ws + WS_SSQ), (float*)(F.ws + WS_SLAB)};\
            if (REPS(T_G4) > 1) { pg8::EpiNone E0; pg8::gemm_phase<pg8::EpiNone, pg8::TailSplitOrder, true, true>(F.lds + RING_OFF, g, S, E0); }\
            pg8::gemm_phase<pg8::EpiResid, pg8::TailSplitOrder, true, true>(F.lds + RING_OFF, g, S, E);\
        } SEAM(pb + 8);\
        if (IN(pb + 9)) { tail_fixup_phase(F); } SEAM(pb + 9);\
    } while (0)
    LAYER_PAIR(0);
    LAYER_PAIR(1);
#undef LAYER_PAIR
    if (IN(21)) { for (int rep = 0; rep < REPS(T_FIN); ++rep) final_phase(F, A); }
#undef IN
#undef SEAM
}

extern "C" void kernel_launch(void* const* d_in, const int* in_sizes, int n_in, void* d_out, int out_size, void* d_ws, size_t ws_size, hipStream_t stream) {
    static int grid = 0;
    if (grid == 0) {
        if (n_in != 19 || (size_t)out_size != O_END || ws_size < WS_END) { fprintf(stderr, "kernel_launch: unexpected shapes: n_in %d out %d ws %zu (need %zu)\n", n_in, out_size, ws_size, (size_t)WS_END); grid = -1; return; }
        int dev = 0, cus = 0, per_cu = 0;
        if (hipGetDevice(&dev) != hipSuccess || hipDeviceGetAttribute(&cus, hipDeviceAttributeMultiprocessorCount, dev) != hipSuccess) { grid = -1; return; }
        if (hipFuncSetAttribute((const void*)trunk_fwd, hipFuncAttributeMaxDynamicSharedMemorySize, LDS_BYTES) != hipSuccess) { fprintf(stderr, "kernel_launch: hipFuncSetAttribute failed\n"); grid = -1; return; }
        if (hipOccupancyMaxActiveBlocksPerMultiprocessor(&per_cu, (const void*)trunk_fwd, NWAVES * 64, LDS_BYTES) != hipSuccess || per_cu < 1)
            fprintf(stderr, "kernel_launch: occupancy query reports %d workgroups per CU\n", per_cu);
        (void)hipGetLastError();
        grid = cus;
    }
    if (grid < 0) return;
    if (hipMemsetAsync((char*)d_ws + WS_CTL, 0, CTL_ZERO_BYTES, stream) != hipSuccess) return;
    Args a{};
    for (int i = 0; i < 19; ++i) a.in[i] = (const float*)d_in[i];
    a.out = (float*)d_out; a.ws = (unsigned char*)d_ws;
#if MK_N_LAUNCHES == 1
    a.ph_lo = 0; a.ph_hi = N_PHASES;
    hipLaunchKernelGGL(trunk_fwd, dim3(grid), dim3(NWAVES * 64), LDS_BYTES, stream, a);
#else
    for (int ph = 0; ph < N_PHASES; ++ph) { a.ph_lo = ph; a.ph_hi = ph + 1; hipLaunchKernelGGL(trunk_fwd, dim3(grid), dim3(NWAVES * 64), LDS_BYTES, stream, a); }
#endif
}
```

Before: 11.78 ms.

## Store split-K tail slabs in bf16, skip padded rows, and retune small phases

The split-K tail partials of the short-conv in/out GEMMs are now stored to the slab as bf16 instead of fp32, and the padded second half of the tail panel is skipped. The fixup and sc_elem readers are updated to unpack bf16. The change also rewrites sc_elem's tail handling so rows are spread across workgroups, replaces a shuffle-based prefix scan with a DPP scan, batches loads in the scale and RSTD loops, fully unrolls the weight-transpose loops, and sets a different wgm for the sc_out GEMM. Storing partials in bf16 halves slab traffic but rounds each partial before it is summed, which loses some precision.

```diff
diff --git a/kernel.hip b/kernel.hip
--- a/kernel.hip
+++ b/kernel.hip
@@ -12,6 +12,7 @@
 typedef short bf16x8 __attribute__((ext_vector_type(8)));
 typedef float f32x4 __attribute__((ext_vector_type(4)));
 typedef unsigned u32x4 __attribute__((ext_vector_type(4)));
+typedef unsigned u32x2 __attribute__((ext_vector_type(2)));
 constexpr int M_MAIN_PANELS = 64;
 constexpr int BM = 256, BK = 64, HALF = 128, HTB = HALF * BK * 2  , STAGE_BYTES = 8 * HTB, NXCD = 8, WGM = 8;
 
@@ -72,6 +73,7 @@
 };
 
 __device__ __forceinline__ unsigned cvt_pk_bf16(float lo, float hi) { unsigned r; asm volatile("v_cvt_pk_bf16_f32 %0, %1, %2" : "=v"(r) : "v"(lo), "v"(hi)); return r; }
+__device__ __forceinline__ unsigned cvt_pk_bf16_nv(float lo, float hi) { unsigned r; asm("v_cvt_pk_bf16_f32 %0, %1, %2" : "=v"(r) : "v"(lo), "v"(hi)); return r; }
 
 struct EpiSsdIn {
     static constexpr bool PERM = true, AFTER_DRAIN = false, KSCALE = false;
@@ -136,12 +138,15 @@
     __device__ __forceinline__ void operator()(const f32x4 (&acc)[2][2][4][2], const Unit& u, int wr, int wc, int fr, int fq) const {
         const int j0 = u.pn * 64 + wc * 16 + fq * 4;
         if (u.pm >= M_MAIN_PANELS) {
-            float* sl = SLAB + (size_t)(u.kt0 / u.nkt) * (256 * 16384) + (size_t)(wr * 64 + fr) * 16384 + j0;
-#pragma unroll
-            for (int ai = 0; ai < 2; ++ai)
-#pragma unroll
-                for (int m = 0; m < 4; ++m) { float* p = sl + (size_t)(ai * HALF + m * 16) * 16384;
-                    *(f32x4*)(p) = acc[ai][0][m][0]; *(f32x4*)(p + 4096) = acc[ai][0][m][1]; *(f32x4*)(p + 8192) = acc[ai][1][m][0]; *(f32x4*)(p + 12288) = acc[ai][1][m][1]; }
+            int tz = threadIdx.x; asm volatile("" : "+v"(tz)); const int wid_ = tz >> 6, ln_ = tz & 63;
+            bf16_t* sl = (bf16_t*)SLAB + (size_t)(u.kt0 / u.nkt) * (256 * 16384) + (unsigned)(((wid_ >> 2) * 64 + (ln_ & 15)) * 16384 + u.pn * 64 + (wid_ & 3) * 16 + (ln_ >> 4) * 4);
+#pragma unroll
+            for (int ai = 0; ai < 2; ++ai) {
+                if (ai == 1 && wr == 1) continue;
+#pragma unroll
+                for (int m = 0; m < 4; ++m) { bf16_t* p = sl + (size_t)(ai * HALF + m * 16) * 16384;
+#pragma unroll
+                    for (int ty = 0; ty < 4; ++ty) { const f32x4 v = acc[ai][ty >> 1][m][ty & 1]; u32x2 w; w.x = cvt_pk_bf16_nv(v[0], v[1]); w.y = cvt_pk_bf16_nv(v[2], v[3]); *(u32x2*)(p + ty * 4096) = w; } } }
             return;
         }
         const int row0 = u.pm * BM + wr * 64 + fr;
@@ -190,19 +195,33 @@
 #pragma unroll
                 for (int n = 0; n < 2; ++n) acc[ai][bj][m][n] = acc[ai][bj][m][n] * ratio; }
 }
-struct EpiResid {
+template <bool BSLAB> struct EpiResidT {
     static constexpr bool PERM = true, AFTER_DRAIN = false, KSCALE = false;
     bf16_t* H; float* SSQ; float* SLAB;
     __device__ __forceinline__ void operator()(const f32x4 (&acc)[2][2][4][2], const Unit& u, int wr, int wc, int fr, int fq) const {
         const int row0 = u.pm * BM + wr * 64 + fr, col0 = u.pn * BM + wc * 32 + 8 * fq;
         if (u.pm >= M_MAIN_PANELS) {
+            if constexpr (BSLAB) {
+            int tz = threadIdx.x; asm volatile("" : "+v"(tz)); const int wid_ = tz >> 6, ln_ = tz & 63;
+            bf16_t* sl = (bf16_t*)SLAB + (size_t)(u.kt0 / u.nkt) * (256 * 4096) + (unsigned)(((wid_ >> 2) * 64 + (ln_ & 15)) * 4096 + u.pn * BM + (wid_ & 3) * 32 + 8 * (ln_ >> 4));
+#pragma unroll
+            for (int ai = 0; ai < 2; ++ai) {
+                if (ai == 1 && wr == 1) continue;
+#pragma unroll
+                for (int m = 0; m < 4; ++m)
+#pragma unroll
+                    for (int bj = 0; bj < 2; ++bj) { bf16_t* p = sl + (size_t)(ai * HALF + m * 16) * 4096 + bj * HALF; const f32x4 v0 = acc[ai][bj][m][0], v1 = acc[ai][bj][m][1];
+                        u32x4 w; w.x = cvt_pk_bf16_nv(v0[0], v0[1]); w.y = cvt_pk_bf16_nv(v0[2], v0[3]); w.z = cvt_pk_bf16_nv(v1[0], v1[1]); w.w = cvt_pk_bf16_nv(v1[2], v1[3]); *(u32x4*)p = w; } }
+            } else {
             float* sl = SLAB + (size_t)(u.kt0 / u.nkt) * (256 * 4096) + (size_t)(wr * 64 + fr) * 4096 + col0;
 #pragma unroll
-            for (int ai = 0; ai < 2; ++ai)
+            for (int ai = 0; ai < 2; ++ai) {
+                if (ai == 1 && wr == 1) continue;
 #pragma unroll
                 for (int m = 0; m < 4; ++m)
 #pragma unroll
-                    for (int bj = 0; bj < 2; ++bj) { float* p = sl + (size_t)(ai * HALF + m * 16) * 4096 + bj * HALF; *(f32x4*)p = acc[ai][bj][m][0]; *(f32x4*)(p + 4) = acc[ai][bj][m][1]; }
+                    for (int bj = 0; bj < 2; ++bj) { float* p = sl + (size_t)(ai * HALF + m * 16) * 4096 + bj * HALF; *(f32x4*)p = acc[ai][bj][m][0]; *(f32x4*)(p + 4) = acc[ai][bj][m][1]; } }
+            }
             return;
         }
         const unsigned off0 = ((unsigned)row0 * 4096u + (unsigned)col0) * 2u;
@@ -229,6 +248,8 @@
         }
     }
 };
+typedef EpiResidT<false> EpiResid;
+typedef EpiResidT<true> EpiResidB;
 
 struct EpiResidN {
     static constexpr bool PERM = true, AFTER_DRAIN = false, KSCALE = true;
@@ -520,7 +541,7 @@
 template <int SCPERM>
 __device__ __forceinline__ void p0_transpose_item(const float* W, int K, int N, const float* ksc, bf16* WT, LAS float* scr, int item, int lane) {
     const int nblk = N / 32, kb = item / nblk, nb = item % nblk, k0 = 64 * kb, n0 = 32 * nb;
-#pragma unroll 8
+#pragma unroll
     for (int i = 0; i < 32; ++i) { const int kk = 2 * i + (lane >> 5); scr[kk * 33 + (lane & 31)] = __builtin_nontemporal_load(W + (size_t)(k0 + kk) * N + n0 + (lane & 31)) * ksc[k0 + kk]; }
     LDS_WAIT(); asm volatile("" ::: "memory");
     const int c = lane & 7;
@@ -542,7 +563,7 @@
     if (r < I_C) { p0_transpose_item<1>(A.in[15] + (size_t)j * D * SC_PROJ, D, SC_PROJ, A.in[6] + (size_t)(2 * j + 1) * D, (bf16*)(F.ws + WS_W_SC_IN + j * SZ_W_SC_IN1), scr, r, F.lane); return; } r -= I_C;
     { const float* W = A.in[17] + (size_t)j * D * D; bf16* WT = (bf16*)(F.ws + WS_W_SC_OUT + j * SZ_W_SC_OUT1);
       const int nblk = D / 32, kb = r / nblk, nb = r % nblk, k0 = 64 * kb, n0 = 32 * nb; const int lane = F.lane;
-#pragma unroll 8
+#pragma unroll
       for (int i = 0; i < 32; ++i) { const int kk = 2 * i + (lane >> 5); scr[kk * 33 + (lane & 31)] = __builtin_nontemporal_load(W + (size_t)(k0 + kk) * D + n0 + (lane & 31)); }
       LDS_WAIT(); asm volatile("" ::: "memory");
       const int c = lane & 7;
@@ -686,6 +707,15 @@
     const s16x4 lo = __builtin_amdgcn_ds_read_tr16_b64_v4i16((LAS s16x4*)p);
     const s16x4 hi = __builtin_amdgcn_ds_read_tr16_b64_v4i16((LAS s16x4*)(p + 4 * stride));
     return __builtin_shufflevector(lo, hi, 0, 1, 2, 3, 4, 5, 6, 7);
+}
+__device__ __forceinline__ float wave_prefix_sum_dpp(float x) {
+    x += __builtin_bit_cast(float, __builtin_amdgcn_update_dpp(0, __builtin_bit_cast(int, x), 0x111, 0xf, 0xf, true));
+    x += __builtin_bit_cast(float, __builtin_amdgcn_update_dpp(0, __builtin_bit_cast(int, x), 0x112, 0xf, 0xf, true));
+    x += __builtin_bit_cast(float, __builtin_amdgcn_update_dpp(0, __builtin_bit_cast(int, x), 0x114, 0xf, 0xf, true));
+    x += __builtin_bit_cast(float, __builtin_amdgcn_update_dpp(0, __builtin_bit_cast(int, x), 0x118, 0xf, 0xf, true));
+    x += __builtin_bit_cast(float, __builtin_amdgcn_update_dpp(0, __builtin_bit_cast(int, x), 0x142, 0xa, 0xf, false));
+    x += __builtin_bit_cast(float, __builtin_amdgcn_update_dpp(0, __builtin_bit_cast(int, x), 0x143, 0xc, 0xf, false));
+    return x;
 }
 __device__ __forceinline__ void ssd_scan_phase(Frame& F, const Args& A, int j) {
     constexpr int S128 = 272, S64 = 144;
@@ -722,7 +752,7 @@
 #define SCAN_DTLOAD(r0_, nt_) ((sm_h >= 0 && lane < (nt_)) ? DT[(size_t)((r0_) + lane) * NH + head_s] : 0.f)
 #define SCAN_SMALL(dtv_, par_) do { if (sm_h >= 0) { const int hh = sm_h; LAS float* sm_ = SM + (par_) * SM_STRIDE; \
             const float dt_ = (dtv_); float acs_ = dt_ * (A_own * 1.44269504f); \
-            _Pragma("unroll") for (int o_ = 1; o_ < 64; o_ <<= 1) { const float v_ = __shfl_up(acs_, o_); if (lane >= o_) acs_ += v_; } \
+            acs_ = wave_prefix_sum_dpp(acs_); \
             const float r0_ = __shfl(acs_, 15), r1_ = __shfl(acs_, 31), r2_ = __shfl(acs_, 47), atot_ = __shfl(acs_, 63); \
             const float myr_ = lane < 16 ? r0_ : lane < 32 ? r1_ : lane < 48 ? r2_ : atot_;              \
             sm_[SM_ACS + hh * 64 + lane] = acs_; sm_[SM_EA + hh * 64 + lane] = __builtin_amdgcn_exp2f(acs_); sm_[SM_DTD + hh * 64 + lane] = dt_; sm_[SM_DTE + hh * 64 + lane] = dt_ * __builtin_amdgcn_exp2f(atot_ - acs_); \
@@ -854,11 +884,14 @@
 __device__ __forceinline__ void ssd_scale_phase(Frame& F) {
     const float* YSQ = (const float*)(F.ws + WS_YSQ); float* CG = (float*)(F.ws + WS_CG);
     const int gw = F.vcu * NWAVES + F.wave, NGW = F.G * NWAVES;
-    for (int m = gw; m < M_PAD; m += NGW) {
-        f32x2 v = *(const f32x2*)(YSQ + (size_t)m * NH + 2 * F.lane);
-        float sq = (m < M_REAL) ? v[0] + v[1] : 0.f;
-        sq += __shfl_xor(sq, 1); sq += __shfl_xor(sq, 2); sq += __shfl_xor(sq, 4);
-        if ((F.lane & 7) == 0) CG[(size_t)m * 8 + (F.lane >> 3)] = rsqrtf(sq * (1.f / 1024.f) + EPS);
+    for (int m0 = gw; m0 < M_PAD; m0 += 9 * NGW) { float sv[9];
+#pragma unroll
+        for (int i = 0; i < 9; ++i) { const int m = m0 + i * NGW; sv[i] = 0.f;
+            if (m < M_REAL) { const f32x2 v = *(const f32x2*)(YSQ + (size_t)m * NH + 2 * F.lane); sv[i] = v[0] + v[1]; } }
+#pragma unroll
+        for (int i = 0; i < 9; ++i) { const int m = m0 + i * NGW; float sq = sv[i];
+            sq += __shfl_xor(sq, 1); sq += __shfl_xor(sq, 2); sq += __shfl_xor(sq, 4);
+            if (m < M_PAD && (F.lane & 7) == 0) CG[(size_t)m * 8 + (F.lane >> 3)] = rsqrtf(sq * (1.f / 1024.f) + EPS); }
     }
 }
 
@@ -866,56 +899,47 @@
 #pragma unroll
     for (int e = 0; e < 8; ++e) f[e] = 0.f;
 #pragma unroll
-    for (int k = 0; k < 4; ++k) { const float* p = SLAB + (size_t)k * (256 * 16384) + (size_t)r * 16384 + type * 4096 + c0; const f32x4 a = *(const f32x4*)p, b = *(const f32x4*)(p + 4);
-        f[0] += a[0]; f[1] += a[1]; f[2] += a[2]; f[3] += a[3]; f[4] += b[0]; f[5] += b[1]; f[6] += b[2]; f[7] += b[3]; }
+    for (int k = 0; k < 4; ++k) { float t[8]; unpack8(*(const v4u*)((const bf16*)SLAB + (size_t)k * (256 * 16384) + (size_t)r * 16384 + type * 4096 + c0), t);
+#pragma unroll
+        for (int e = 0; e < 8; ++e) f[e] += t[e]; }
 }
 __device__ __forceinline__ void sc_elem_phase(Frame& F, const Args& A, int j) {
     const bf16* GC = (const bf16*)(F.ws + WS_GC); const float* SLAB = (const float*)(F.ws + WS_SLAB);
     bf16* Y = (bf16*)(F.ws + WS_Y); const float* RSTD = (const float*)(F.ws + WS_RSTD);
     const float* cw = A.in[16] + (size_t)j * 3 * D; const float* st_in = A.in[4] + (size_t)j * NSB * 2 * D;
-    const bool tail_wg = (F.G > 24) && (F.vcu < 12);
-    const int c0 = tail_wg ? F.wave * 512 + F.lane * 8 : F.tid * 8;
+    const int c0 = F.tid * 8;
     float w[3][8];
 #pragma unroll
     for (int k = 0; k < 3; ++k) { const f32x4 a = *(const f32x4*)(cw + (size_t)k * D + c0), b = *(const f32x4*)(cw + (size_t)k * D + c0 + 4);
         w[k][0] = a[0]; w[k][1] = a[1]; w[k][2] = a[2]; w[k][3] = a[3]; w[k][4] = b[0]; w[k][5] = b[1]; w[k][6] = b[2]; w[k][7] = b[3]; }
-    if (tail_wg || F.G <= 24) {
-        for (int t = tail_wg ? F.vcu : 0; t < 12; t += tail_wg ? 12 : 1) {
-          for (int sl = tail_wg ? 0 : 0; sl < (tail_wg ? 1 : 8); ++sl) {
-            const int cc = tail_wg ? c0 : sl * 512 + F.lane * 8;
-            if (!tail_wg && F.wave != 0) continue;
-            if (!tail_wg && F.vcu != 0) continue;
-            const int seg = (t < 4) ? t * 257 : NB * 257 + (t - 4);
-            const Seg s = seg_decode(seg);
-            float ww[3][8];
-#pragma unroll
-            for (int k = 0; k < 3; ++k) { const f32x4 a = *(const f32x4*)(cw + (size_t)k * D + cc), b = *(const f32x4*)(cw + (size_t)k * D + cc + 4);
-                ww[k][0] = a[0]; ww[k][1] = a[1]; ww[k][2] = a[2]; ww[k][3] = a[3]; ww[k][4] = b[0]; ww[k][5] = b[1]; ww[k][6] = b[2]; ww[k][7] = b[3]; }
-            float r2[8], r1[8];
-            if (s.is_sample) {
-#pragma unroll
-                for (int d = 2; d >= 1; --d) { float (&dst)[8] = (d == 2) ? r2 : r1; const float* p = st_in + ((size_t)s.b * 2 + (2 - d)) * D + cc; const f32x4 a = *(const f32x4*)p, b = *(const f32x4*)(p + 4);
-                    dst[0] = a[0]; dst[1] = a[1]; dst[2] = a[2]; dst[3] = a[3]; dst[4] = b[0]; dst[5] = b[1]; dst[6] = b[2]; dst[7] = b[3]; } }
+    for (int r = F.vcu; r < 192; r += F.G) {
+        const int row = ROW_META + r, i = r & 15; const bool samp = r >= 64; const int bs = samp ? (r - 64) >> 4 : 0;
+        float r2[8], r1[8];
+#pragma unroll
+        for (int d = 2; d >= 1; --d) { float (&dst)[8] = (d == 2) ? r2 : r1;
+            if (i >= d) { float cf[8], vf[8]; sc_tail_sum(SLAB, r - d, 2, c0, cf); sc_tail_sum(SLAB, r - d, 3, c0, vf); const float rs = RSTD[row - d], rs2 = rs * rs;
+#pragma unroll
+                for (int e = 0; e < 8; ++e) dst[e] = cf[e] * vf[e] * rs2; }
+            else if (samp) { const float* p = st_in + ((size_t)bs * 2 + (2 + i - d)) * D + c0; const f32x4 a = *(const f32x4*)p, b = *(const f32x4*)(p + 4);
+                dst[0] = a[0]; dst[1] = a[1]; dst[2] = a[2]; dst[3] = a[3]; dst[4] = b[0]; dst[5] = b[1]; dst[6] = b[2]; dst[7] = b[3]; }
             else {
 #pragma unroll
-                for (int e = 0; e < 8; ++e) { r2[e] = 0.f; r1[e] = 0.f; } }
-            for (int i = 0; i < 16; ++i) { const int row = s.row0 + i; const float rs = RSTD[row], rs2 = rs * rs;
-                float gf[8], bf[8], cf[8], vf[8], o[8];
-                sc_tail_sum(SLAB, row - ROW_META, 0, cc, gf); sc_tail_sum(SLAB, row - ROW_META, 1, cc, bf); sc_tail_sum(SLAB, row - ROW_META, 2, cc, cf); sc_tail_sum(SLAB, row - ROW_META, 3, cc, vf);
-#pragma unroll
-                for (int e = 0; e < 8; ++e) { const float cv = cf[e] * vf[e] * rs2; const float conv = ww[0][e] * r2[e] + ww[1][e] * r1[e] + ww[2][e] * cv;
-                    o[e] = silu_f(gf[e] * rs) * (bf[e] * rs) * conv; r2[e] = r1[e]; r1[e] = cv; }
-                *(v4u*)(Y + (size_t)row * D + cc) = pack8(o); }
-            if (s.is_last) {
-                GAS float* ob = F.out + O_SC_S + ((size_t)j * NSB + s.b) * 2 * D + cc;
-                *(GAS f32x4*)(ob) = (f32x4){r2[0], r2[1], r2[2], r2[3]}; *(GAS f32x4*)(ob + 4) = (f32x4){r2[4], r2[5], r2[6], r2[7]};
-                *(GAS f32x4*)(ob + D) = (f32x4){r1[0], r1[1], r1[2], r1[3]}; *(GAS f32x4*)(ob + D + 4) = (f32x4){r1[4], r1[5], r1[6], r1[7]}; }
-          }
-        }
-        if (tail_wg) return;
-    }
-    const int nwg = tail_wg ? 0 : (F.G > 24 ? F.G - 12 : F.G), rank = (F.G > 24) ? F.vcu - 12 : F.vcu;
-    for (int n = rank; n < NB * 256; n += nwg) {
+                for (int e = 0; e < 8; ++e) dst[e] = 0.f; } }
+        __builtin_amdgcn_sched_barrier(0);
+        const float rs = RSTD[row], rs2 = rs * rs;
+        float gf[8], bf[8], cf[8], vf[8], o[8], cv[8];
+        sc_tail_sum(SLAB, r, 0, c0, gf); sc_tail_sum(SLAB, r, 1, c0, bf); sc_tail_sum(SLAB, r, 2, c0, cf); sc_tail_sum(SLAB, r, 3, c0, vf);
+#pragma unroll
+        for (int e = 0; e < 8; ++e) { cv[e] = cf[e] * vf[e] * rs2; const float conv = w[0][e] * r2[e] + w[1][e] * r1[e] + w[2][e] * cv[e];
+            o[e] = silu_f(gf[e] * rs) * (bf[e] * rs) * conv; }
+        *(v4u*)(Y + (size_t)row * D + c0) = pack8(o);
+        if (samp && i == 15) {
+            GAS float* ob = F.out + O_SC_S + ((size_t)j * NSB + bs) * 2 * D + c0;
+            *(GAS f32x4*)(ob) = (f32x4){r1[0], r1[1], r1[2], r1[3]}; *(GAS f32x4*)(ob + 4) = (f32x4){r1[4], r1[5], r1[6], r1[7]};
+            *(GAS f32x4*)(ob + D) = (f32x4){cv[0], cv[1], cv[2], cv[3]}; *(GAS f32x4*)(ob + D + 4) = (f32x4){cv[4], cv[5], cv[6], cv[7]}; }
+        __builtin_amdgcn_sched_barrier(0);
+    }
+    for (int n = F.vcu; n < NB * 256; n += F.G) {
         const int b = n >> 8, k = (n & 255) + 1; const int row0 = b * SEQ + 16 * (k - 1);
         float r2[8], r1[8];
 #pragma unroll
@@ -963,15 +987,19 @@
     }
 }
 
-__device__ __forceinline__ void tail_fixup_phase(Frame& F) {
+template <bool BSLAB> __device__ __forceinline__ void tail_fixup_phase(Frame& F) {
     bf16* H = (bf16*)(F.ws + WS_H); float* SSQ = (float*)(F.ws + WS_SSQ); const float* SLAB = (const float*)(F.ws + WS_SLAB); float* RSTD = (float*)(F.ws + WS_RSTD);
     LAS float* red = (LAS float*)(F.lds + SMALL_OFF);
-    for (int r = F.vcu; r < 256; r += F.G) {
+    for (int r = F.vcu; r < M_REAL - M_MAIN; r += F.G) {
         const int row = ROW_META + r; const int c = F.tid * 8;
         float f[8]; unpack8(*(const v4u*)(H + (size_t)row * D + c), f);
 #pragma unroll
-        for (int k = 0; k < 16; ++k) { const float* p = SLAB + (size_t)k * (256 * 4096) + (size_t)r * 4096 + c; const f32x4 a = *(const f32x4*)p, b = *(const f32x4*)(p + 4);
-            f[0] += a[0]; f[1] += a[1]; f[2] += a[2]; f[3] += a[3]; f[4] += b[0]; f[5] += b[1]; f[6] += b[2]; f[7] += b[3]; }
+        for (int k = 0; k < 16; ++k) {
+            if constexpr (BSLAB) { float t[8]; unpack8(*(const v4u*)((const bf16*)SLAB + (size_t)k * (256 * 4096) + (size_t)r * 4096 + c), t);
+#pragma unroll
+                for (int e = 0; e < 8; ++e) f[e] += t[e]; }
+            else { const float* p = SLAB + (size_t)k * (256 * 4096) + (size_t)r * 4096 + c; const f32x4 a = *(const f32x4*)p, b = *(const f32x4*)(p + 4);
+                f[0] += a[0]; f[1] += a[1]; f[2] += a[2]; f[3] += a[3]; f[4] += b[0]; f[5] += b[1]; f[6] += b[2]; f[7] += b[3]; } }
         float ss = 0.f;
 #pragma unroll
         for (int e = 0; e < 8; ++e) ss += f[e] * f[e];
@@ -986,7 +1014,11 @@
             SSQ[(size_t)row * 64 + F.tid] = (F.tid == 0) ? t : 0.f; if (F.tid == 0) RSTD[row] = rsqrtf(t * (1.f / D) + EPS); }
     }
     { const int gw = F.vcu * NWAVES + F.wave, NGW = F.G * NWAVES;
-      for (int m = gw; m < M_MAIN; m += NGW) { const float t = wave_sum(SSQ[(size_t)m * 64 + F.lane]); if (F.lane == 0) RSTD[m] = rsqrtf(t * (1.f / D) + EPS); } }
+      for (int m0 = gw; m0 < M_MAIN; m0 += 8 * NGW) { float v[8];
+#pragma unroll
+          for (int i = 0; i < 8; ++i) { const int m = m0 + i * NGW; v[i] = (m < M_MAIN) ? SSQ[(size_t)m * 64 + F.lane] : 0.f; }
+#pragma unroll
+          for (int i = 0; i < 8; ++i) { const int m = m0 + i * NGW; const float t = wave_sum(v[i]); if (m < M_MAIN && F.lane == 0) RSTD[m] = rsqrtf(t * (1.f / D) + EPS); } } }
 }
 
 enum { T_PRO = 0, T_G1 = 1, T_CONV = 2, T_SCAN = 3, T_NORM = 4, T_G2 = 5, T_FIX2 = 6, T_G3 = 7, T_SCE = 8, T_G4 = 9, T_FIX4 = 10, T_FIN = 11 };
@@ -1036,7 +1068,7 @@
             pg8::EpiResidN E{pg8::EpiResid{(pg8::bf16_t*)(F.ws + WS_H), (float*)(F.ws + WS_SSQ), (float*)(F.ws + WS_SLAB)}, (const float*)(F.ws + WS_CG)};\
             pg8::gemm_phase<pg8::EpiResidN, pg8::TailSplitOrder, true, true>(F.lds + RING_OFF, g, S, E);\
         } SEAM(pb + 4);\
-        if (IN(pb + 5)) { tail_fixup_phase(F); } SEAM(pb + 5);\
+        if (IN(pb + 5)) { tail_fixup_phase<false>(F); } SEAM(pb + 5);\
         if (IN(pb + 6)) {\
             pg8::Gemm g{(const pg8::bf16_t*)(F.ws + WS_H), (const pg8::bf16_t*)(F.ws + WS_W_SC_IN + lp * SZ_W_SC_IN1), M_MAIN, SC_PROJ, D};\
             pg8::TailSplitOrder S; S.init(M_MAIN, SC_PROJ, D, F.G, (int)blockIdx.x); S.KS = 4;\
@@ -1047,12 +1079,12 @@
         if (IN(pb + 7)) { for (int rep = 0; rep < REPS(T_SCE); ++rep) sc_elem_phase(F, A, lp); } SEAM(pb + 7);\
         if (IN(pb + 8)) {\
             pg8::Gemm g{(const pg8::bf16_t*)(F.ws + WS_Y), (const pg8::bf16_t*)(F.ws + WS_W_SC_OUT + lp * SZ_W_SC_OUT1), M_MAIN, D, D};\
-            pg8::TailSplitOrder S; S.init(M_MAIN, D, D, F.G, (int)blockIdx.x); S.KS = 16;\
-            pg8::EpiResid E{(pg8::bf16_t*)(F.ws + WS_H), (float*)(F.ws + WS_SSQ), (float*)(F.ws + WS_SLAB)};\
+            pg8::TailSplitOrder S; S.init(M_MAIN, D, D, F.G, (int)blockIdx.x); S.KS = 16; S.wgm = 4;\
+            pg8::EpiResidB E{(pg8::bf16_t*)(F.ws + WS_H), (float*)(F.ws + WS_SSQ), (float*)(F.ws + WS_SLAB)};\
             if (REPS(T_G4) > 1) { pg8::EpiNone E0; pg8::gemm_phase<pg8::EpiNone, pg8::TailSplitOrder, true, true>(F.lds + RING_OFF, g, S, E0); }\
-            pg8::gemm_phase<pg8::EpiResid, pg8::TailSplitOrder, true, true>(F.lds + RING_OFF, g, S, E);\
+            pg8::gemm_phase<pg8::EpiResidB, pg8::TailSplitOrder, true, true>(F.lds + RING_OFF, g, S, E);\
         } SEAM(pb + 8);\
-        if (IN(pb + 9)) { tail_fixup_phase(F); } SEAM(pb + 9);\
+        if (IN(pb + 9)) { tail_fixup_phase<true>(F); } SEAM(pb + 9);\
     } while (0)
     LAYER_PAIR(0);
     LAYER_PAIR(1);
```

After: 11.59 ms. About the same (-1.7%).
